# Performance work log

Hardware: AMD Instinct MI355X
Metric: run time of the kernel (lower is better)

The kernel has to match this reference:

```python
"""One inference step of a 2-layer hybrid decoder trunk for a prompt group and a sample group sharing the same weights.

Layer (post-norm, DeepNorm residual scaling, adaLN conditioning):
  u  = x*(1+scale1(c)) + shift1(c)
  [mLSTM heads | dilated-window attention heads] = split(u @ w_in)   (one combined input projection)
  x  = LayerNorm(ALPHA*x + (1+gate1(c)) * (concat(head groups) @ w_out))
  u2 = x*(1+scale2(c)) + shift2(c)
  x  = LayerNorm(ALPHA*x + (1+gate2(c)) * ConvFFN(u2))
ConvFFN: (silu(causal_dwconv3(u2 @ W_g)) * (u2 @ W_v)) @ W_down.

Inputs:
  x_prompt (BATCH, SEQ, D_MODEL), x_sample (DEC_BATCH, DEC_SEQ, D_MODEL)
  cache_k_win, cache_v_win (DEPTH, DEC_BATCH, min(MAX_WINDOW, PAST_LEN), H_A, HEAD_DIM)  rotated keys / values of the last positions
  state_C (DEPTH, DEC_BATCH, H_M, DK_M, DV_M)  stabilised mLSTM matrix memory (stored key-major, C^T)
  state_n (DEPTH, DEC_BATCH, H_M, DK_M), state_m (DEPTH, DEC_BATCH, H_M)
  state_conv (DEPTH, DEC_BATCH, CONV_W-1, D_FF)  last up-projected gate rows of the ConvFFN
  c_prompt (BATCH, D_MODEL), c_sample (DEC_BATCH, D_MODEL), then weights stacked over DEPTH.
Returns tuple:
  y_prompt (BATCH, SEQ, D_MODEL), y_sample (DEC_BATCH, DEC_SEQ, D_MODEL),
  k_win_prompt, v_win_prompt (DEPTH, BATCH, min(MAX_WINDOW, SEQ), H_A, HEAD_DIM),
  C_prompt (DEPTH, BATCH, H_M, DK_M, DV_M), n_prompt (DEPTH, BATCH, H_M, DK_M), m_prompt (DEPTH, BATCH, H_M),
  conv_prompt (DEPTH, BATCH, CONV_W-1, D_FF),
  k_win_sample, v_win_sample (DEPTH, DEC_BATCH, DEC_SEQ, H_A, HEAD_DIM)  (new rows),
  C_sample, n_sample, m_sample (updated states, leading DEC_BATCH), conv_sample (DEPTH, DEC_BATCH, CONV_W-1, D_FF).
"""
import functools
import jax
import jax.numpy as jnp
from jax import lax

D_MODEL = 2048
BATCH = 1
SEQ = 8192
DEPTH = 2
DEC_BATCH = 32
DEC_SEQ = 8
PAST_LEN = 8192

HEAD_DIM = 128
N_HEADS_TOTAL = D_MODEL // HEAD_DIM
H_M = N_HEADS_TOTAL // 2
H_A = N_HEADS_TOTAL - H_M
DK_M = HEAD_DIM // 2
DV_M = HEAD_DIM
MLSTM_CHUNK = 64
DILATIONS = ((128, 1), (512, 4), (2048, 16))
MAX_WINDOW = 2048
ATT_BLOCK = 128
ROPE_THETA = 10000.0
D_FF = 5632
CONV_W = 3
ALPHA = (2 * DEPTH) ** 0.25
BETA = (8 * DEPTH) ** -0.25
LN_EPS = 1e-5
HEAD_NORM_EPS = 1e-6
IN_SIZES = (H_M * DK_M, H_M * DK_M, H_M * DV_M, H_M * DV_M, H_M, H_M,
            H_A * HEAD_DIM, H_A * HEAD_DIM, H_A * HEAD_DIM)
D_IN = sum(IN_SIZES)


def _layer_norm(x, g, b):
    xf = x.astype(jnp.float32)
    mu = jnp.mean(xf, -1, keepdims=True)
    var = jnp.mean(jnp.square(xf - mu), -1, keepdims=True)
    y = (xf - mu) * lax.rsqrt(var + LN_EPS) * g.astype(jnp.float32) + b.astype(jnp.float32)
    return y.astype(x.dtype)


def _rope(x, pos):
    half = HEAD_DIM // 2
    inv = ROPE_THETA ** (-jnp.arange(half, dtype=jnp.float32) / half)
    ang = pos.astype(jnp.float32)[:, None] * inv[None, :]
    cos = jnp.cos(ang)[None, :, None, :]
    sin = jnp.sin(ang)[None, :, None, :]
    xf = x.astype(jnp.float32)
    x1, x2 = xf[..., :half], xf[..., half:]
    return jnp.concatenate([x1 * cos - x2 * sin, x2 * cos + x1 * sin], -1).astype(x.dtype)


def _split_cols(p):
    outs, start = [], 0
    for n in IN_SIZES:
        outs.append(p[..., start:start + n])
        start += n
    return outs


def _project_in(u, w_in, b_gate, pos):
    B, T, _ = u.shape
    f32 = jnp.float32
    qm, km, vm, om, ig, fg, qa, ka, va = _split_cols(u @ w_in)
    qm = qm.reshape(B, T, H_M, DK_M).astype(f32)
    km = km.reshape(B, T, H_M, DK_M).astype(f32) * (DK_M ** -0.5)
    vm = vm.reshape(B, T, H_M, DV_M).astype(f32)
    ig = ig.astype(f32) + b_gate[0].astype(f32)
    lf = jax.nn.log_sigmoid(fg.astype(f32) + b_gate[1].astype(f32))
    qa = _rope(qa.reshape(B, T, H_A, HEAD_DIM), pos)
    ka = _rope(ka.reshape(B, T, H_A, HEAD_DIM), pos)
    va = va.reshape(B, T, H_A, HEAD_DIM)
    return qm, km, vm, om, ig, lf, qa, ka, va


def _mlstm_chunk(carry, inp):
    C0, n0, m0 = carry
    q, k, v, ig, lf = inp
    L = q.shape[1]
    b = jnp.cumsum(lf, axis=1)
    causal = jnp.arange(L)[:, None] >= jnp.arange(L)[None, :]
    dmat = b[:, :, None] - b[:, None] + ig[:, None]
    dmat = jnp.where(causal[None, :, :, None], dmat, -jnp.inf)
    m_inter = b + m0[:, None]
    m = jnp.maximum(m_inter, dmat.max(axis=2))
    w = jnp.exp(dmat - m[:, :, None])
    g = jnp.exp(m_inter - m)
    s = jnp.einsum('bthk,bshk->btsh', q, k) * w
    num = g[..., None] * jnp.einsum('bthk,bhkv->bthv', q, C0) + jnp.einsum('btsh,bshv->bthv', s, v)
    den = g * jnp.einsum('bthk,bhk->bth', q, n0) + s.sum(2)
    h = num / jnp.maximum(jnp.abs(den), jnp.exp(-m))[..., None]
    a = b[:, -1:] - b + ig
    m_end = jnp.maximum(b[:, -1] + m0, a.max(1))
    ws = jnp.exp(a - m_end[:, None])
    g_end = jnp.exp(b[:, -1] + m0 - m_end)
    C1 = g_end[..., None, None] * C0 + jnp.einsum('bsh,bshk,bshv->bhkv', ws, k, v)
    n1 = g_end[..., None] * n0 + jnp.einsum('bsh,bshk->bhk', ws, k)
    return (C1, n1, m_end), h


def _mlstm_prompt(q, k, v, ig, lf):
    B, S = q.shape[:2]
    L = MLSTM_CHUNK
    NC = S // L

    def chunks(x):
        return jnp.moveaxis(x.reshape((B, NC, L) + x.shape[2:]), 1, 0)

    f32 = jnp.float32
    init = (jnp.zeros((B, H_M, DK_M, DV_M), f32), jnp.zeros((B, H_M, DK_M), f32), jnp.zeros((B, H_M), f32))
    state, h = lax.scan(_mlstm_chunk, init, (chunks(q), chunks(k), chunks(v), chunks(ig), chunks(lf)))
    h = jnp.moveaxis(h, 0, 1).reshape(B, S, H_M, DV_M)
    return h, state


def _dilated_branch_prompt(q, k, v, window, dil):
    B, S, H, D = q.shape
    U = S // dil
    nb = -(-U // ATT_BLOCK)
    Up = nb * ATT_BLOCK

    def sub(x):
        return jnp.transpose(x.reshape(B, U, dil, H, D), (0, 2, 1, 3, 4))

    qs = jnp.pad(sub(q), ((0, 0), (0, 0), (0, Up - U), (0, 0), (0, 0))).reshape(B, dil, nb, ATT_BLOCK, H, D)

    def kwin(x):
        xp = jnp.pad(sub(x), ((0, 0), (0, 0), (ATT_BLOCK, Up - U), (0, 0), (0, 0)))
        xp = xp.reshape(B, dil, nb + 1, ATT_BLOCK, H, D)
        return jnp.concatenate([xp[:, :, :-1], xp[:, :, 1:]], axis=3)

    ks, vs = kwin(k), kwin(v)
    s = jnp.einsum('bgnqhd,bgnkhd->bgnhqk', qs, ks)
    qi = jnp.arange(ATT_BLOCK)[:, None]
    ki = jnp.arange(2 * ATT_BLOCK)[None, :]
    dist = qi + ATT_BLOCK - ki
    key_sub = jnp.arange(nb)[:, None, None] * ATT_BLOCK - ATT_BLOCK + ki[None]
    valid = (dist >= 0) & (dist <= window // dil) & (key_sub >= 0)
    s = jnp.where(valid[:, None], s, -jnp.inf)
    m = s.max(-1)
    p = jnp.exp(s - m[..., None])
    den = p.sum(-1)
    num = jnp.einsum('bgnhqk,bgnkhd->bgnqhd', p, vs)

    def unsub(y):
        y = y.reshape((B, dil, Up) + y.shape[4:])[:, :, :U]
        y = jnp.moveaxis(y, 1, 2)
        return y.reshape((B, S) + y.shape[3:])

    return unsub(num), unsub(jnp.swapaxes(m, -1, -2)), unsub(jnp.swapaxes(den, -1, -2))


def _dilated_branch_sample(q, k_all, v_all, window, dil):
    T = q.shape[1]
    n_buf = k_all.shape[1] - T
    J = window // dil + 1
    idx = n_buf + jnp.arange(T)[:, None] - dil * jnp.arange(J)[None, :]
    valid = idx >= 0
    idxc = jnp.maximum(idx, 0)
    kg = k_all[:, idxc]
    vg = v_all[:, idxc]
    s = jnp.einsum('bthd,btjhd->bthj', q, kg)
    s = jnp.where(valid[None, :, None, :], s, -jnp.inf)
    m = s.max(-1)
    p = jnp.exp(s - m[..., None])
    den = p.sum(-1)
    num = jnp.einsum('bthj,btjhd->bthd', p, vg)
    return num, m, den


def _combine(parts):
    M = parts[0][1]
    for _, m, _ in parts[1:]:
        M = jnp.maximum(M, m)
    num, m0, den0 = parts[0]
    w0 = jnp.exp(m0 - M)
    acc_num = w0[..., None] * num
    acc_den = w0 * den0
    for num, m, den in parts[1:]:
        w = jnp.exp(m - M)
        acc_num = acc_num + w[..., None] * num
        acc_den = acc_den + w * den
    return acc_num / acc_den[..., None]


def _mixer_merge(h, om, g_head, att, w_out):
    B, T = h.shape[:2]
    hn = h * lax.rsqrt(jnp.mean(h * h, -1, keepdims=True) + HEAD_NORM_EPS) * g_head.astype(jnp.float32)
    hm = hn.reshape(B, T, H_M * DV_M) * jax.nn.sigmoid(om.astype(jnp.float32))
    cat = jnp.concatenate([hm, att.reshape(B, T, H_A * HEAD_DIM)], -1).astype(w_out.dtype)
    return cat @ w_out


def _conv_ffn(u, buf, w_up, conv_w, conv_b, w_down):
    T = u.shape[1]
    gv = u @ w_up
    g, v = gv[..., :D_FF], gv[..., D_FF:]
    gp = jnp.concatenate([buf.astype(g.dtype), g], axis=1)
    acc = gp[:, 0:T] * conv_w[0]
    for j in range(1, CONV_W):
        acc = acc + gp[:, j:j + T] * conv_w[j]
    a = jax.nn.silu(acc + conv_b) * v
    return a @ w_down, gp[:, T:]


def _prompt_core(qm, km, vm, ig, lf, qa, ka, va):
    S = qm.shape[1]
    h, (C, n, m) = _mlstm_prompt(qm, km, vm, ig, lf)
    q = qa.astype(jnp.float32) * (HEAD_DIM ** -0.5)
    k = ka.astype(jnp.float32)
    v = va.astype(jnp.float32)
    att = _combine([_dilated_branch_prompt(q, k, v, w, d) for (w, d) in DILATIONS])
    wp = min(MAX_WINDOW, S)
    return h, att, (ka[:, S - wp:], va[:, S - wp:], C, n, m)


def _sample_core(qm, km, vm, ig, lf, qa, ka, va, cache_k, cache_v, C0, n0, m0):
    f32 = jnp.float32
    (C, n, m), h = _mlstm_chunk((C0.astype(f32), n0.astype(f32), m0.astype(f32)), (qm, km, vm, ig, lf))
    q = qa.astype(f32) * (HEAD_DIM ** -0.5)
    k_all = jnp.concatenate([cache_k.astype(f32), ka.astype(f32)], axis=1)
    v_all = jnp.concatenate([cache_v.astype(f32), va.astype(f32)], axis=1)
    att = _combine([_dilated_branch_sample(q, k_all, v_all, w, d) for (w, d) in DILATIONS])
    return h, att, (ka, va, C, n, m)


def _trunk_layer(x, c, pos, core, conv_buf, w_ada, b_ada, w_in, b_gate, g_head, w_out,
                 ln1_g, ln1_b, w_up, conv_w, conv_b, w_down, ln2_g, ln2_b):
    mod = (jax.nn.silu(c) @ w_ada + b_ada)[:, None, :]
    sh1, sc1, gt1, sh2, sc2, gt2 = jnp.split(mod, 6, axis=-1)
    u = x * (1 + sc1) + sh1
    qm, km, vm, om, ig, lf, qa, ka, va = _project_in(u, w_in, b_gate, pos)
    h, att, mix_state = core(qm, km, vm, ig, lf, qa, ka, va)
    mix = _mixer_merge(h, om, g_head, att, w_out)
    x = _layer_norm(ALPHA * x + (1 + gt1) * mix, ln1_g, ln1_b)
    u2 = x * (1 + sc2) + sh2
    f, new_buf = _conv_ffn(u2, conv_buf, w_up, conv_w, conv_b, w_down)
    x = _layer_norm(ALPHA * x + (1 + gt2) * f, ln2_g, ln2_b)
    return x, mix_state, new_buf


def setup_inputs(seed: int = 0) -> dict:
    key = jax.random.key(seed)
    ks = jax.random.split(key, 32)
    f32 = jnp.float32

    def nrm(k, shape, s):
        return s * jax.random.normal(k, shape, f32)

    wb = min(MAX_WINDOW, PAST_LEN)
    b_gate = jnp.stack([nrm(ks[0], (DEPTH, H_M), 0.1),
                        jnp.linspace(3.0, 6.0, H_M, dtype=f32)[None, :] + nrm(ks[1], (DEPTH, H_M), 0.1)], axis=1)
    return {
        'x_prompt': nrm(ks[2], (BATCH, SEQ, D_MODEL), 1.0),
        'x_sample': nrm(ks[3], (DEC_BATCH, DEC_SEQ, D_MODEL), 1.0),
        'cache_k_win': nrm(ks[4], (DEPTH, DEC_BATCH, wb, H_A, HEAD_DIM), 1.0),
        'cache_v_win': nrm(ks[5], (DEPTH, DEC_BATCH, wb, H_A, HEAD_DIM), 1.0),
        'state_C': nrm(ks[6], (DEPTH, DEC_BATCH, H_M, DK_M, DV_M), 1.0),
        'state_n': nrm(ks[7], (DEPTH, DEC_BATCH, H_M, DK_M), 1.0),
        'state_m': nrm(ks[8], (DEPTH, DEC_BATCH, H_M), 1.0),
        'state_conv': nrm(ks[9], (DEPTH, DEC_BATCH, CONV_W - 1, D_FF), 1.0),
        'c_prompt': nrm(ks[10], (BATCH, D_MODEL), 1.0),
        'c_sample': nrm(ks[11], (DEC_BATCH, D_MODEL), 1.0),
        'w_ada': nrm(ks[12], (DEPTH, D_MODEL, 6 * D_MODEL), 0.1 * D_MODEL ** -0.5),
        'b_ada': nrm(ks[13], (DEPTH, 6 * D_MODEL), 0.02),
        'w_in': nrm(ks[14], (DEPTH, D_MODEL, D_IN), D_MODEL ** -0.5),
        'b_gate': b_gate,
        'g_head': 1.0 + nrm(ks[15], (DEPTH, H_M, DV_M), 0.02),
        'w_out': nrm(ks[16], (DEPTH, D_MODEL, D_MODEL), BETA * D_MODEL ** -0.5),
        'ln1_g': 1.0 + nrm(ks[17], (DEPTH, D_MODEL), 0.02),
        'ln1_b': nrm(ks[18], (DEPTH, D_MODEL), 0.02),
        'w_up': nrm(ks[19], (DEPTH, D_MODEL, 2 * D_FF), D_MODEL ** -0.5),
        'conv_w': nrm(ks[20], (DEPTH, CONV_W, D_FF), CONV_W ** -0.5),
        'conv_b': nrm(ks[21], (DEPTH, D_FF), 0.02),
        'w_down': nrm(ks[22], (DEPTH, D_FF, D_MODEL), BETA * (2.0 / (D_FF + D_MODEL)) ** 0.5),
        'ln2_g': 1.0 + nrm(ks[23], (DEPTH, D_MODEL), 0.02),
        'ln2_b': nrm(ks[24], (DEPTH, D_MODEL), 0.02),
    }


def reference(x_prompt, x_sample, cache_k_win, cache_v_win, state_C, state_n, state_m, state_conv,
              c_prompt, c_sample, w_ada, b_ada, w_in, b_gate, g_head, w_out, ln1_g, ln1_b,
              w_up, conv_w, conv_b, w_down, ln2_g, ln2_b):
    B, S = x_prompt.shape[:2]
    T = x_sample.shape[1]
    pos_p = jnp.arange(S, dtype=jnp.int32)
    pos_s = PAST_LEN + jnp.arange(T, dtype=jnp.int32)
    xp, xs = x_prompt, x_sample
    kp_l, vp_l, Cp_l, np_l, mp_l, bp_l = [], [], [], [], [], []
    ks_l, vs_l, Cs_l, ns_l, ms_l, bs_l = [], [], [], [], [], []
    for l in range(DEPTH):
        wl = (w_ada[l], b_ada[l], w_in[l], b_gate[l], g_head[l], w_out[l], ln1_g[l], ln1_b[l],
              w_up[l], conv_w[l], conv_b[l], w_down[l], ln2_g[l], ln2_b[l])
        buf0 = jnp.zeros((B, CONV_W - 1, D_FF), xp.dtype)
        xp, (kp, vp, Cp, n_p, mp), bp = _trunk_layer(xp, c_prompt, pos_p, _prompt_core, buf0, *wl)
        core_s = functools.partial(_sample_core, cache_k=cache_k_win[l], cache_v=cache_v_win[l],
                                   C0=state_C[l], n0=state_n[l], m0=state_m[l])
        xs, (ksn, vsn, Cs, n_s, ms), bs = _trunk_layer(xs, c_sample, pos_s, core_s, state_conv[l], *wl)
        kp_l.append(kp); vp_l.append(vp); Cp_l.append(Cp); np_l.append(n_p); mp_l.append(mp); bp_l.append(bp)
        ks_l.append(ksn); vs_l.append(vsn); Cs_l.append(Cs); ns_l.append(n_s); ms_l.append(ms); bs_l.append(bs)
    return (xp, xs,
            jnp.stack(kp_l), jnp.stack(vp_l), jnp.stack(Cp_l), jnp.stack(np_l), jnp.stack(mp_l), jnp.stack(bp_l),
            jnp.stack(ks_l), jnp.stack(vs_l), jnp.stack(Cs_l), jnp.stack(ns_l), jnp.stack(ms_l), jnp.stack(bs_l))
```

## Files before the change

### kernel.hip

```cpp
#include <hip/hip_runtime.h>
#include <cstdio>
#include <cstdint>
namespace pg8 {
#define PG8_LAS __attribute__((address_space(3)))
typedef unsigned short bf16_t;
typedef short bf16x8 __attribute__((ext_vector_type(8)));
typedef float f32x4 __attribute__((ext_vector_type(4)));
typedef unsigned u32x4 __attribute__((ext_vector_type(4)));
constexpr int BM = 256, BK = 64, HALF = 128, HTB = HALF * BK * 2  , STAGE_BYTES = 8 * HTB, NXCD = 8, WGM = 8;

__host__ __device__ __forceinline__ int lds_byte(int r, int c) { const int st = (r >> 4) * 2 + (c >> 5), rr = r & 15, cc = c & 31, ob = rr * 64 + cc * 2; return st * 1024 + (ob ^ (((ob >> 9) & 1) << 5)); }
__host__ __device__ __forceinline__ void stage_rc(int b, int& R, int& C) { const int st = b / 1024, sb = b % 1024, swz = sb ^ (((sb >> 9) & 1) << 5); R = (st >> 1) * 16 + swz / 64; C = (st & 1) * 32 + (swz % 64) / 2; }
__host__ __device__ __forceinline__ int perm32(int rho) { const int n = rho >> 4, i = rho & 15; return 8 * (i >> 2) + 4 * n + (i & 3); }

struct Unit { int pm, pn; };
struct Gemm { const bf16_t* A; const bf16_t* Bt; int M, N, K; };

struct StaticOrder {
    int nM, nN, nwg, G, c;
    __host__ __device__ void init(int M, int N, int G_, int c_) { nM = M / BM; nN = N / BM; nwg = nM * nN; G = G_; c = c_; }
    __host__ __device__ bool next(int i, Unit& u) const {
        const long L = (long)i * G + c; if (L >= nwg) return false;
        int wgid = (int)L; { const int q = nwg / NXCD, r = nwg % NXCD, xcd = wgid % NXCD, off = wgid / NXCD; wgid = (xcd < r ? xcd * (q + 1) : r * (q + 1) + (xcd - r) * q) + off; }
        const int nig = WGM * nN, gid = wgid / nig, fm = gid * WGM, gsz = (nM - fm) < WGM ? (nM - fm) : WGM;
        u.pm = fm + ((wgid % nig) % gsz); u.pn = (wgid % nig) / gsz; return true;
    }
    __device__ __forceinline__ void a_ready(const Unit&) const {}
    __device__ __forceinline__ void done(const Unit&) const {}
};

__device__ __forceinline__ unsigned cvt_pk_bf16(float lo, float hi) { unsigned r; asm volatile("v_cvt_pk_bf16_f32 %0, %1, %2" : "=v"(r) : "v"(lo), "v"(hi)); return r; }
template <class Epi, class Sched, bool ALIGN_EPI = false, bool SP2 = false>
__device__ __forceinline__ void gemm_phase(PG8_LAS unsigned char* lds, const Gemm g, const Sched& S, const Epi& E) {
    int tid_ = threadIdx.x; asm volatile("" : "+v"(tid_));
    const int tid = tid_, wid = __builtin_amdgcn_readfirstlane(tid >> 6), lane = tid & 63, wr = wid >> 2, wc = wid & 3, fr = lane & 15, fq = lane >> 4;
    const int K = g.K, nt = K / BK;
    unsigned voffA[2], voffB[2];
#pragma unroll
    for (int i = 0; i < 2; ++i) { int R, C; stage_rc(tid * 16 + i * 8192, R, C); const int Rb = Epi::PERM ? ((R & ~31) + perm32(R & 31)) : R;
        voffA[i] = (unsigned)(R * K + C) * 2u; voffB[i] = (unsigned)(Rb * K + C) * 2u; }
    const size_t kstep = (size_t)(BK * 2);
    const size_t hstep = (size_t)HALF * K * 2;
    const size_t tstep = 2 * hstep;
    const unsigned ldsw = (unsigned)wid * 1024u;
    const int aoff = lds_byte(wr * 64 + fr, fq * 8), boff = lds_byte(wc * 32 + fr, fq * 8);
#define PG8_SA(b, h) (((b) * 2 + (h)) * HTB)
#define PG8_SB(b, h) ((4 + (b) * 2 + (h)) * HTB)
#define PG8_STAGE(bufoff, gbase, voff) do { _Pragma("unroll") for (int _i = 0; _i < 2; ++_i) \
        __builtin_amdgcn_global_load_lds((const unsigned*)((const char*)(gbase) + (voff)[_i]), (PG8_LAS unsigned*)(lds + (bufoff) + ldsw + _i * 8192), 16, 0, 0); } while (0)
#define PG8_LDA(dst, b, h) do { _Pragma("unroll") for (int m = 0; m < 4; ++m) _Pragma("unroll") for (int k = 0; k < 2; ++k) dst[m][k] = *(const PG8_LAS bf16x8*)(lds + PG8_SA(b, h) + aoff + m * 2048 + k * 1024); } while (0)
#define PG8_LDB(dst, b, h) do { _Pragma("unroll") for (int n = 0; n < 2; ++n) _Pragma("unroll") for (int k = 0; k < 2; ++k) dst[n][k] = *(const PG8_LAS bf16x8*)(lds + PG8_SB(b, h) + boff + n * 2048 + k * 1024); } while (0)
#define PG8_MMA(ai, bj, At, Bt) do { __builtin_amdgcn_s_setprio(1); _Pragma("unroll") for (int m = 0; m < 4; ++m) _Pragma("unroll") for (int n = 0; n < 2; ++n) _Pragma("unroll") for (int k = 0; k < 2; ++k) \
        acc[ai][bj][m][n] = __builtin_amdgcn_mfma_f32_16x16x32_bf16(Bt[n][k], At[m][k], acc[ai][bj][m][n], 0, 0, 0); __builtin_amdgcn_s_setprio(0); } while (0)
#define PG8_WAIT_V(n) asm volatile("s_waitcnt vmcnt(" #n ")" ::: "memory")
#define PG8_WAIT_L(n) asm volatile("s_waitcnt lgkmcnt(" #n ")" ::: "memory")
#define PG8_BAR __builtin_amdgcn_s_barrier()
#define PG8_SCHED __builtin_amdgcn_sched_barrier(0)
    Unit cur, nxt; int ui = 0;
    if (!S.next(0, cur)) return;
    f32x4 acc[2][2][4][2];
#pragma unroll
    for (int a = 0; a < 2; ++a)
#pragma unroll
        for (int b = 0; b < 2; ++b)
#pragma unroll
            for (int m = 0; m < 4; ++m)
#pragma unroll
                for (int n = 0; n < 2; ++n) acc[a][b][m][n] = (f32x4){0.f, 0.f, 0.f, 0.f};
    bf16x8 At[4][2], B0[2][2], B1[2][2];
    const char* cA = (const char*)g.A + (size_t)cur.pm * tstep; const char* cB = (const char*)g.Bt + (size_t)cur.pn * tstep;
    S.a_ready(cur);
    if constexpr (SP2) {
        PG8_STAGE(PG8_SB(0, 0), cB, voffB); PG8_STAGE(PG8_SB(0, 1), cB + hstep, voffB); PG8_STAGE(PG8_SA(0, 0), cA, voffA); PG8_STAGE(PG8_SA(0, 1), cA + hstep, voffA);
        if (wr == 1) PG8_BAR;
        PG8_WAIT_V(2); PG8_BAR;
        PG8_STAGE(PG8_SB(1, 0), cB + kstep, voffB); PG8_STAGE(PG8_SA(1, 0), cA + kstep, voffA); PG8_STAGE(PG8_SB(1, 1), cB + hstep + kstep, voffB);
        PG8_WAIT_V(6); PG8_BAR;
    } else {
        PG8_STAGE(PG8_SB(0, 0), cB, voffB); PG8_STAGE(PG8_SA(0, 0), cA, voffA); PG8_STAGE(PG8_SB(0, 1), cB + hstep, voffB); PG8_STAGE(PG8_SA(0, 1), cA + hstep, voffA);
        if (wr == 1) PG8_BAR;
        PG8_WAIT_V(4); PG8_BAR;
        PG8_STAGE(PG8_SB(1, 0), cB + kstep, voffB); PG8_STAGE(PG8_SA(1, 0), cA + kstep, voffA); PG8_STAGE(PG8_SB(1, 1), cB + hstep + kstep, voffB);
        PG8_WAIT_V(6); PG8_BAR;
    }
    for (;;) {
        const bool has_next = S.next(ui + 1, nxt);
        const char* nA = has_next ? (const char*)g.A + (size_t)nxt.pm * tstep : cA; const char* nB = has_next ? (const char*)g.Bt + (size_t)nxt.pn * tstep : cB;
        for (int t = 0; t < nt; t += 2) {
            const bool last = (t == nt - 2);
            const char* a1 = cA + (size_t)(t + 1) * kstep;
            const char* a2 = last ? nA : cA + (size_t)(t + 2) * kstep; const char* b2 = last ? nB : cB + (size_t)(t + 2) * kstep;
            const char* a3 = a2 + kstep; const char* b3 = b2 + kstep;
            if (last && has_next) S.a_ready(nxt);
            if constexpr (SP2) {
            PG8_LDB(B0, 0, 0); PG8_LDB(B1, 0, 1); PG8_SCHED; PG8_LDA(At, 0, 0); PG8_STAGE(PG8_SA(1, 1), a1 + hstep, voffA);
            PG8_WAIT_V(8); PG8_WAIT_L(0); PG8_BAR; PG8_MMA(0, 0, At, B0); PG8_MMA(0, 1, At, B1); PG8_BAR; PG8_SCHED;
            PG8_LDA(At, 0, 1); PG8_STAGE(PG8_SB(0, 0), b2, voffB); PG8_STAGE(PG8_SB(0, 1), b2 + hstep, voffB); PG8_STAGE(PG8_SA(0, 0), a2, voffA);
            PG8_WAIT_V(8); PG8_WAIT_L(0); PG8_BAR; PG8_MMA(1, 0, At, B0); PG8_MMA(1, 1, At, B1); PG8_BAR; PG8_SCHED;
            PG8_LDB(B0, 1, 0); PG8_LDB(B1, 1, 1); PG8_SCHED; PG8_LDA(At, 1, 0); PG8_STAGE(PG8_SA(0, 1), a2 + hstep, voffA);
            PG8_WAIT_V(8); PG8_WAIT_L(0); PG8_BAR; PG8_MMA(0, 0, At, B0); PG8_MMA(0, 1, At, B1); PG8_BAR; PG8_SCHED;
            PG8_LDA(At, 1, 1); PG8_STAGE(PG8_SB(1, 0), b3, voffB); PG8_STAGE(PG8_SB(1, 1), b3 + hstep, voffB); PG8_STAGE(PG8_SA(1, 0), a3, voffA);
            PG8_WAIT_V(8); PG8_WAIT_L(0); PG8_BAR; PG8_MMA(1, 0, At, B0); PG8_MMA(1, 1, At, B1); PG8_BAR; PG8_SCHED;
            } else {
            PG8_LDB(B0, 0, 0); PG8_SCHED; PG8_LDA(At, 0, 0); PG8_STAGE(PG8_SA(1, 1), a1 + hstep, voffA);
            PG8_WAIT_L(8); PG8_BAR; PG8_WAIT_L(0); PG8_MMA(0, 0, At, B0); PG8_BAR; PG8_SCHED;
            PG8_LDB(B1, 0, 1); PG8_STAGE(PG8_SB(0, 0), b2, voffB);
            PG8_BAR; PG8_WAIT_L(0); PG8_MMA(0, 1, At, B1); PG8_BAR;
            PG8_LDA(At, 0, 1); PG8_STAGE(PG8_SA(0, 0), a2, voffA);
            PG8_BAR; PG8_WAIT_L(0); PG8_MMA(1, 0, At, B0); PG8_BAR; PG8_SCHED;
            PG8_STAGE(PG8_SB(0, 1), b2 + hstep, voffB);
            PG8_WAIT_V(6); PG8_BAR; PG8_MMA(1, 1, At, B1); PG8_BAR;
            PG8_LDB(B0, 1, 0); PG8_SCHED; PG8_LDA(At, 1, 0); PG8_STAGE(PG8_SA(0, 1), a2 + hstep, voffA);
            PG8_WAIT_L(8); PG8_BAR; PG8_WAIT_L(0); PG8_MMA(0, 0, At, B0); PG8_BAR; PG8_SCHED;
            PG8_LDB(B1, 1, 1); PG8_STAGE(PG8_SB(1, 0), b3, voffB);
            PG8_BAR; PG8_WAIT_L(0); PG8_MMA(0, 1, At, B1); PG8_BAR;
            PG8_LDA(At, 1, 1); PG8_STAGE(PG8_SA(1, 0), a3, voffA);
            PG8_BAR; PG8_WAIT_L(0); PG8_MMA(1, 0, At, B0); PG8_BAR; PG8_SCHED;
            PG8_STAGE(PG8_SB(1, 1), b3 + hstep, voffB);
            PG8_WAIT_V(6); PG8_BAR; PG8_MMA(1, 1, At, B1); PG8_BAR;
            }
        }
        if constexpr (ALIGN_EPI) { if (wr == 0) PG8_BAR; }
        if constexpr (!Epi::AFTER_DRAIN) { E(acc, cur, wr, wc, fr, fq); S.done(cur); }
        if (!has_next) break;
#pragma unroll
        for (int a = 0; a < 2; ++a)
#pragma unroll
            for (int b = 0; b < 2; ++b)
#pragma unroll
                for (int m = 0; m < 4; ++m)
#pragma unroll
                    for (int n = 0; n < 2; ++n) acc[a][b][m][n] = (f32x4){0.f, 0.f, 0.f, 0.f};
        cur = nxt; cA = nA; cB = nB; ++ui;
        if constexpr (ALIGN_EPI) { if (wr == 1) PG8_BAR; }
    }
    PG8_WAIT_V(0);
    if constexpr (!ALIGN_EPI) { if (wr == 0) PG8_BAR; }
    PG8_BAR;
    if constexpr (Epi::AFTER_DRAIN) { E.fused(acc, cur, wr, wc, fr, fq, lds, wid, lane); S.done(cur); }
#undef PG8_SA
#undef PG8_SB
#undef PG8_STAGE
#undef PG8_LDA
#undef PG8_LDB
#undef PG8_MMA
#undef PG8_WAIT_V
#undef PG8_WAIT_L
#undef PG8_BAR
#undef PG8_SCHED
}
}

#define DI __device__ __forceinline__
#define GAS __attribute__((address_space(1)))
#define LAS __attribute__((address_space(3)))
typedef unsigned short bf16;
typedef float f32x4 __attribute__((ext_vector_type(4)));
typedef float f32x16 __attribute__((ext_vector_type(16)));
typedef short bf16x8 __attribute__((ext_vector_type(8)));
typedef short s16x4 __attribute__((ext_vector_type(4)));
typedef unsigned u32x4 __attribute__((ext_vector_type(4)));
typedef unsigned u32x2 __attribute__((ext_vector_type(2)));
typedef GAS unsigned gu32;
#define RLX_AGENT __ATOMIC_RELAXED, __HIP_MEMORY_SCOPE_AGENT
#define LDS_WAIT() asm volatile("s_waitcnt lgkmcnt(0)" ::: "memory")
#define VM_WAIT() asm volatile("s_waitcnt vmcnt(0)" ::: "memory")

constexpr int DM = 2048, SEQ = 8192, NSMP = 256, MR = SEQ + NSMP, DFF = 5632, NUP = 2 * DFF, NINP = 6400, DIN = 6160, NMOD = 6 * DM, PW = 6144;
constexpr int NCH = 128, LCH = 64, NHM = 8, NUNIT = NCH * NHM;
constexpr float ALPHA_RES = 1.4142135623730951f;
constexpr float QSCALE = 0.12751743082459868f;
constexpr float LOG2E = 1.4426950408889634f;
constexpr int NWAVES = 8, NTHR = 512;

constexpr size_t O_XP = 0, O_XS = 16777216, O_KP = 17301504, O_VP = 21495808, O_CP = 25690112, O_NP = 25821184, O_MP = 25822208, O_BP = 25822224,
                 O_KS = 25844752, O_VS = 26369040, O_CS = 26893328, O_NS = 31087632, O_MS = 31120400, O_BS = 31120912, O_END = 31841808;

constexpr size_t al256(size_t x) { return (x + 255) & ~(size_t)255; }
constexpr size_t WS_CTL = 0, CTL_ZERO_BYTES = 1u << 20;
constexpr size_t WS_MOD  = CTL_ZERO_BYTES;
constexpr size_t WS_ROPE = WS_MOD  + al256((size_t)2 * 33 * NMOD * 4);
constexpr size_t WS_WIN  = WS_ROPE + al256((size_t)2 * 8200 * 64 * 4);
constexpr size_t WS_WOUT = WS_WIN  + (size_t)2 * NINP * DM * 2;
constexpr size_t WS_WUP  = WS_WOUT + (size_t)2 * DM * DM * 2;
constexpr size_t WS_WDN  = WS_WUP  + (size_t)2 * NUP * DM * 2;
constexpr size_t WS_U    = WS_WDN  + (size_t)2 * DM * DFF * 2;
constexpr size_t WS_P    = WS_U    + (size_t)MR * DM * 2;
constexpr size_t WS_IG   = WS_P    + (size_t)MR * PW * 2;
constexpr size_t WS_LF   = WS_IG   + al256((size_t)MR * 8 * 4);
constexpr size_t WS_SCAL = WS_LF   + al256((size_t)MR * 8 * 4);
constexpr size_t WS_DCT  = WS_SCAL + (size_t)NUNIT * 192 * 4;
constexpr size_t WS_CST  = WS_DCT  + al256((size_t)NUNIT * 129 * 64 * 4);
constexpr size_t WS_MST  = WS_CST  + (size_t)NUNIT * 160 * 64 * 2;
constexpr size_t WS_OPART= WS_MST  + al256((size_t)NUNIT * 4);
constexpr size_t WS_ML   = WS_OPART+ (size_t)3 * SEQ * 1024 * 2;
constexpr size_t WS_CAT  = WS_ML   + (size_t)3 * SEQ * 8 * 2 * 4;
constexpr size_t WS_Y    = WS_CAT  + (size_t)MR * DM * 2;
constexpr size_t WS_XA   = WS_Y    + (size_t)MR * DM * 4;
constexpr size_t WS_XR   = WS_XA   + (size_t)MR * DM * 4;
constexpr size_t WS_GV   = WS_XR   + (size_t)MR * DM * 4;
constexpr size_t WS_ACT  = WS_GV   + (size_t)MR * NUP * 2;
constexpr size_t WS_END  = WS_ACT  + (size_t)MR * DFF * 2;
constexpr int CW_BAR = 4096;

constexpr int RING_BYTES = 131072, LDSCTL_OFF = RING_BYTES, MISC_OFF = LDSCTL_OFF + 320, LDS_BYTES = 147456;

DI unsigned f2bf(float f) { unsigned u = __builtin_bit_cast(unsigned, f); return (u + 0x7fffu + ((u >> 16) & 1u)) >> 16; }
DI unsigned pk2(float lo, float hi) { return f2bf(lo) | (f2bf(hi) << 16); }
DI float bf2f(unsigned b) { return __builtin_bit_cast(float, b << 16); }
DI float bflo(unsigned w) { return __builtin_bit_cast(float, w << 16); }
DI float bfhi(unsigned w) { return __builtin_bit_cast(float, w & 0xffff0000u); }
DI f32x4 ld4(const float* p) { return *(const GAS f32x4*)p; }
DI void st4(float* p, f32x4 v) { *(GAS f32x4*)p = v; }
DI u32x4 ld16(const void* p) { return *(const GAS u32x4*)p; }
DI void st16(void* p, u32x4 v) { *(GAS u32x4*)p = v; }
DI u32x2 ld8(const void* p) { return *(const GAS u32x2*)p; }
DI void st8(void* p, u32x2 v) { *(GAS u32x2*)p = v; }
DI float ldf(const float* p) { return *(const GAS float*)p; }
DI void stf(float* p, float v) { *(GAS float*)p = v; }
DI bf16x8 ldfrag(const bf16* p) { return __builtin_bit_cast(bf16x8, *(const GAS u32x4*)p); }
DI float fexp2(float x) { return __builtin_amdgcn_exp2f(x); }
DI float fexp(float x) { return __builtin_amdgcn_exp2f(x * LOG2E); }
DI float frcp(float x) { return __builtin_amdgcn_rcpf(x); }
DI float sigmoidf_(float x) { return frcp(1.f + fexp(-x)); }
DI float siluf_(float x) { return x * sigmoidf_(x); }
DI int crow(int reg, int h) { return (reg & 3) + 8 * (reg >> 2) + 4 * h; }
DI f32x16 zero16() { f32x16 z; for (int i = 0; i < 16; ++i) z[i] = 0.f; return z; }
#define MFMA32(a, b, c) __builtin_amdgcn_mfma_f32_32x32x16_bf16((a), (b), (c), 0, 0, 0)
DI float wave_sum(float v) {
#pragma unroll
    for (int o = 1; o < 64; o <<= 1) v += __shfl_xor(v, o);
    return v;
}
DI float wave_max(float v) {
#pragma unroll
    for (int o = 1; o < 64; o <<= 1) v = fmaxf(v, __shfl_xor(v, o));
    return v;
}
DI bf16x8 pack_step(const f32x16& x, int s) {
    u32x4 p; p[0] = pk2(x[8 * s], x[8 * s + 1]); p[1] = pk2(x[8 * s + 2], x[8 * s + 3]); p[2] = pk2(x[8 * s + 4], x[8 * s + 5]); p[3] = pk2(x[8 * s + 6], x[8 * s + 7]);
    return __builtin_bit_cast(bf16x8, p);
}
DI bf16x8 tr_pair(unsigned tile, int pitch, int s0, int s1, int cbase, int lane) {
    const int i = lane & 15, q = i >> 2, p = i & 3, cb = (lane >> 4) & 1;
    const unsigned a0 = tile + (unsigned)((s0 + q) * pitch + (cbase + 16 * cb + 4 * p) * 2);
    const unsigned a1 = tile + (unsigned)((s1 + q) * pitch + (cbase + 16 * cb + 4 * p) * 2);
    s16x4 lo, hi;
    asm volatile("ds_read_b64_tr_b16 %0, %2\n\tds_read_b64_tr_b16 %1, %3\n\ts_waitcnt lgkmcnt(0)" : "=&v"(lo), "=&v"(hi) : "v"(a0), "v"(a1) : "memory");
    return __builtin_shufflevector(lo, hi, 0, 1, 2, 3, 4, 5, 6, 7);
}

DI int mod_row(int row) { return row < SEQ ? 0 : 1 + ((row - SEQ) >> 3); }

DI int win_src_col(int nb) {
    const int n0 = nb * 32;
    if (n0 < 3072) return n0;
    if (n0 < 5120) {
        const int which = (n0 - 3072) / 1024, rel = (n0 - 3072) % 1024, tile = rel / 256, j0 = rel % 256;
        const int bj = j0 / 128, h2 = (j0 % 128) / 64, ib = (j0 % 64) / 32;
        return 3088 + which * 1024 + (2 * tile + h2) * 128 + bj * 64 + 32 * ib;
    }
    if (n0 < 6144) return 5136 + (n0 - 5120);
    if (n0 == 6144) return 3072;
    return 0;
}
DI void transpose_item(const float* W, int N, int K, bf16* WT, int drow0, int scol0, int k0, LAS float* scr, int lane) {
#pragma unroll 8
    for (int i = 0; i < 32; ++i) { const int kk = 2 * i + (lane >> 5); scr[kk * 33 + (lane & 31)] = ldf(W + (size_t)(k0 + kk) * N + scol0 + (lane & 31)); }
    LDS_WAIT();
    const int c = lane & 7;
#pragma unroll
    for (int j = 0; j < 4; ++j) { const int n = (lane >> 3) + 8 * j; const LAS float* s = scr + (8 * c) * 33 + n;
        u32x4 o; o.x = pk2(s[0 * 33], s[1 * 33]); o.y = pk2(s[2 * 33], s[3 * 33]); o.z = pk2(s[4 * 33], s[5 * 33]); o.w = pk2(s[6 * 33], s[7 * 33]);
        st16(WT + (size_t)(drow0 + n) * K + k0 + 8 * c, o); }
    LDS_WAIT();
}
constexpr int IT_IN = 32 * 200, IT_OUT = 32 * 64, IT_UP = 32 * 352, IT_DN = 88 * 64, IT_LAYER = IT_IN + IT_OUT + IT_UP + IT_DN;

DI void p0_weights(const float* w_in, const float* w_out, const float* w_up, const float* w_down, unsigned char* ws, LAS unsigned char* lds, int gw, int ngw, int wave, int lane) {
    LAS float* scr = (LAS float*)(lds + wave * 16384);
    for (int it = gw; it < 2 * IT_LAYER; it += ngw) {
        const int l = it / IT_LAYER; int r = it % IT_LAYER;
        if (r < IT_IN) { const int kb = r / 200, nb = r % 200;
            transpose_item(w_in + (size_t)l * DM * DIN, DIN, DM, (bf16*)(ws + WS_WIN) + (size_t)l * NINP * DM, nb * 32, win_src_col(nb), kb * 64, scr, lane); continue; }
        r -= IT_IN;
        if (r < IT_OUT) { const int kb = r / 64, nb = r % 64;
            transpose_item(w_out + (size_t)l * DM * DM, DM, DM, (bf16*)(ws + WS_WOUT) + (size_t)l * DM * DM, nb * 32, nb * 32, kb * 64, scr, lane); continue; }
        r -= IT_OUT;
        if (r < IT_UP) { const int kb = r / 352, nb = r % 352;
            transpose_item(w_up + (size_t)l * DM * NUP, NUP, DM, (bf16*)(ws + WS_WUP) + (size_t)l * NUP * DM, nb * 32, nb * 32, kb * 64, scr, lane); continue; }
        r -= IT_UP;
        { const int kb = r / 64, nb = r % 64;
            transpose_item(w_down + (size_t)l * DFF * DM, DM, DFF, (bf16*)(ws + WS_WDN) + (size_t)l * DM * DFF, nb * 32, nb * 32, kb * 64, scr, lane); }
    }
}
DI void p0_rope(float* cosT, float* sinT, int gt, int ngt) {
    for (int e = gt; e < 8200 * 64; e += ngt) {
        const int pos = e >> 6, i = e & 63;
        double inv = 1.0;
        if (i & 1) inv *= 0.8659643233600653;
        if (i & 2) inv *= 0.7498942093324559;
        if (i & 4) inv *= 0.5623413251903491;
        if (i & 8) inv *= 0.31622776601683794;
        if (i & 16) inv *= 0.1;
        if (i & 32) inv *= 0.01;
        double rev = (double)pos * inv * 0.15915494309189535;
        rev = rev - __builtin_rint(rev);
        const float fr = (float)rev;
        stf(cosT + e, __builtin_amdgcn_cosf(fr)); stf(sinT + e, __builtin_amdgcn_sinf(fr));
    }
}
DI void p0_mod(const float* c_prompt, const float* c_sample, const float* w_ada, const float* b_ada, float* MOD, LAS unsigned char* lds, int bid, int G, int tid, int wave, int lane) {
    LAS float* cpl = (LAS float*)(lds + 65536);
    LAS float* red = (LAS float*)(lds + 65536 + 8192);
    const int h = lane >> 5, r31 = lane & 31, kbase = 256 * wave;
    for (int i = tid; i < DM; i += NTHR) cpl[i] = siluf_(ldf(c_prompt + i));
    __syncthreads();
    for (int item = bid; item < 768; item += G) {
        const int l = item / 384, n0 = (item % 384) * 32;
        const float* W = w_ada + (size_t)l * DM * NMOD + n0 + r31;
        f32x16 acc = zero16(); float pacc = 0.f;
#pragma unroll 4
        for (int ks = 0; ks < 16; ++ks) { const int k0 = kbase + 16 * ks + 8 * h; float w[8];
#pragma unroll
            for (int j = 0; j < 8; ++j) w[j] = ldf(W + (size_t)(k0 + j) * NMOD);
            const float* cp = c_sample + (size_t)r31 * DM + k0; const f32x4 ca = ld4(cp), cb = ld4(cp + 4);
            u32x4 pa; pa.x = pk2(siluf_(ca.x), siluf_(ca.y)); pa.y = pk2(siluf_(ca.z), siluf_(ca.w)); pa.z = pk2(siluf_(cb.x), siluf_(cb.y)); pa.w = pk2(siluf_(cb.z), siluf_(cb.w));
            u32x4 p; p.x = pk2(w[0], w[1]); p.y = pk2(w[2], w[3]); p.z = pk2(w[4], w[5]); p.w = pk2(w[6], w[7]);
            acc = MFMA32(__builtin_bit_cast(bf16x8, pa), __builtin_bit_cast(bf16x8, p), acc);
            const LAS f32x4* cq = (const LAS f32x4*)(cpl + k0); const f32x4 c0 = cq[0], c1 = cq[1];
            pacc += c0.x * w[0] + c0.y * w[1] + c0.z * w[2] + c0.w * w[3] + c1.x * w[4] + c1.y * w[5] + c1.z * w[6] + c1.w * w[7]; }
        pacc += __shfl_xor(pacc, 32);
#pragma unroll
        for (int reg = 0; reg < 16; ++reg) red[(wave * 33 + 1 + crow(reg, h)) * 32 + r31] = acc[reg];
        if (h == 0) red[(wave * 33) * 32 + r31] = pacc;
        __syncthreads();
        for (int i = tid; i < 33 * 32; i += NTHR) { const int r = i >> 5, c = i & 31; float s = 0.f;
#pragma unroll
            for (int w = 0; w < 8; ++w) s += red[(w * 33 + r) * 32 + c];
            stf(MOD + ((size_t)l * 33 + r) * NMOD + n0 + c, s + ldf(b_ada + (size_t)l * NMOD + n0 + c)); }
        __syncthreads();
    }
}
DI void modulate_row(const float* xrow, const float* sh, const float* sc, bf16* urow, int lane) {
#pragma unroll
    for (int j = 0; j < 8; ++j) { const int col = 4 * lane + 256 * j; const f32x4 v = ld4(xrow + col), a = ld4(sc + col), b = ld4(sh + col);
        u32x2 o; o.x = pk2(v.x * (1.f + a.x) + b.x, v.y * (1.f + a.y) + b.y); o.y = pk2(v.z * (1.f + a.z) + b.z, v.w * (1.f + a.w) + b.w); st8(urow + col, o); }
}
DI void ln_row(const float* yrow, const float* g, const float* b, float* xo, const float* sh, const float* sc, bf16* urow, int lane) {
    f32x4 v[8]; float s = 0.f;
#pragma unroll
    for (int j = 0; j < 8; ++j) { v[j] = ld4(yrow + 4 * lane + 256 * j); s += (v[j].x + v[j].y) + (v[j].z + v[j].w); }
    const float mean = wave_sum(s) * (1.f / DM); float s2 = 0.f;
#pragma unroll
    for (int j = 0; j < 8; ++j) { v[j] = v[j] - mean; s2 += (v[j].x * v[j].x + v[j].y * v[j].y) + (v[j].z * v[j].z + v[j].w * v[j].w); }
    const float rstd = 1.f / sqrtf(wave_sum(s2) * (1.f / DM) + 1e-5f);
#pragma unroll
    for (int j = 0; j < 8; ++j) { const int col = 4 * lane + 256 * j; const f32x4 gg = ld4(g + col), bb = ld4(b + col); const f32x4 o = v[j] * rstd * gg + bb; st4(xo + col, o);
        if (urow) { const f32x4 a = ld4(sc + col), c = ld4(sh + col); u32x2 w; w.x = pk2(o.x * (1.f + a.x) + c.x, o.y * (1.f + a.y) + c.y); w.y = pk2(o.z * (1.f + a.z) + c.z, o.w * (1.f + a.w) + c.w); st8(urow + col, w); } }
}
#define XB_TMO      128
#define XB_XCNT(j)  (256  + 64 * (j))
#define XB_XSUB(j)  (1280 + 64 * (j))
#define XB_XGEN(j)  (2304 + 64 * (j))
#define XB_TOP      3328
#define XB_TOPGEN   3392
#define XCD_BAR_WORDS 3456
#define XB_SPIN_CAP (1u << 18)

__device__ __forceinline__ unsigned xb_ld(unsigned* p)              { return __hip_atomic_load(p, __ATOMIC_RELAXED, __HIP_MEMORY_SCOPE_AGENT); }
__device__ __forceinline__ unsigned xb_add(unsigned* p, unsigned v) { return __hip_atomic_fetch_add(p, v, __ATOMIC_RELAXED, __HIP_MEMORY_SCOPE_AGENT); }
__device__ __forceinline__ unsigned xb_xcc_id() { return (unsigned)__builtin_amdgcn_s_getreg((3 << 11) | 20) & 0xFu; }
#define XB_SPIN(cond, bar) do { unsigned _sp = 0; while (cond) { __builtin_amdgcn_s_sleep(1); \
    if ((++_sp & 255u) == 0u) { if (xb_ld(&(bar)[XB_TMO])) break; if (_sp > XB_SPIN_CAP) { atomicAdd(&(bar)[XB_TMO], 1u); break; } } } } while (0)

struct XcdBarrier {
    unsigned* bar; unsigned x;
    volatile LAS unsigned* st;
};

__device__ __forceinline__ XcdBarrier xcd_barrier_post(unsigned* bar, volatile LAS unsigned* st) {
    XcdBarrier b; b.bar = bar; b.x = xb_xcc_id(); b.st = st;
    if (threadIdx.x == 0) (void)xb_add(&bar[XB_XCNT(b.x)], 1u);
    return b;
}
__device__ __forceinline__ void xcd_barrier_complete(unsigned* bar, unsigned x, unsigned& nloc, unsigned& nx) {
    const unsigned G = gridDim.x * gridDim.y * gridDim.z;
    unsigned sum, cnt, mine, sp = 0u;
    for (;;) {
        sum = 0u; cnt = 0u; mine = 0u;
#pragma unroll
        for (unsigned j = 0; j < 16; ++j) { const unsigned c = xb_ld(&bar[XB_XCNT(j)]); sum += c; cnt += (c > 0u) ? 1u : 0u; mine = (j == x) ? c : mine; }
        if (sum == G) break;
        __builtin_amdgcn_s_sleep(1);
        if ((++sp & 255u) == 0u) { if (xb_ld(&bar[XB_TMO])) break; if (sp > XB_SPIN_CAP) { atomicAdd(&bar[XB_TMO], 1u); break; } }
    }
    nloc = mine > 0u ? mine : 1u; nx = cnt > 0u ? cnt : 1u;
}

__device__ __forceinline__ void xcd_barrier(const XcdBarrier& b) {
    asm volatile("s_waitcnt vmcnt(0)" ::: "memory");
    __syncthreads();
    if (threadIdx.x == 0) {
        unsigned* bar = b.bar;
        __builtin_amdgcn_s_waitcnt(0);
        unsigned nloc = b.st[0], nx = b.st[1];
        if (nloc == 0u) { xcd_barrier_complete(bar, b.x, nloc, nx); b.st[0] = nloc; b.st[1] = nx; }
        const unsigned old = xb_add(&bar[XB_XSUB(b.x)], 1u);
        const unsigned gen = old / nloc;
        if (old + 1u == (gen + 1u) * nloc) {
            __builtin_amdgcn_fence(__ATOMIC_RELEASE, "agent");
            asm volatile("s_waitcnt vmcnt(0)" ::: "memory");
            const unsigned og = xb_add(&bar[XB_TOP], 1u);
            const unsigned tg = og / nx;
            if (og + 1u == (tg + 1u) * nx) xb_add(&bar[XB_TOPGEN], 1u);
            else XB_SPIN(xb_ld(&bar[XB_TOPGEN]) == tg, bar);
            __builtin_amdgcn_fence(__ATOMIC_ACQUIRE, "agent");
            xb_add(&bar[XB_XGEN(b.x)], 1u);
            asm volatile("s_waitcnt vmcnt(0)" ::: "memory");
        } else {
            XB_SPIN(xb_ld(&bar[XB_XGEN(b.x)]) == gen, bar);
            __builtin_amdgcn_fence(__ATOMIC_ACQUIRE, "agent");
            asm volatile("s_waitcnt vmcnt(0)" ::: "memory");
        }
    }
    __syncthreads();
}

DI u32x4 pack8(f32x4 a, f32x4 b) { u32x4 w; w.x = pg8::cvt_pk_bf16(a[0], a[1]); w.y = pg8::cvt_pk_bf16(a[2], a[3]); w.z = pg8::cvt_pk_bf16(b[0], b[1]); w.w = pg8::cvt_pk_bf16(b[2], b[3]); return w; }
DI float logsigmoidf_(float v) { const float e = fexp(-fabsf(v)); return fminf(v, 0.f) - __logf(1.f + e); }

struct EpiIn {
    static constexpr bool PERM = true, AFTER_DRAIN = false;
    unsigned char* wsb; float* outb; const float* bgate; int l;
    DI void operator()(const f32x4 (&acc)[2][2][4][2], const pg8::Unit& u, int wr, int wc, int fr, int fq) const {
        bf16* P = (bf16*)(wsb + WS_P); float* IG = (float*)(wsb + WS_IG); float* LF = (float*)(wsb + WS_LF); const float* cosT = (const float*)(wsb + WS_ROPE); const float* sinT = cosT + 8200 * 64;
        float* kp = outb + O_KP + (size_t)l * 2048 * 1024; float* vp = outb + O_VP + (size_t)l * 2048 * 1024; float* ks = outb + O_KS + (size_t)l * NSMP * 1024; float* vs = outb + O_VS + (size_t)l * NSMP * 1024;
        const int pn = u.pn, rowb = u.pm * 256 + wr * 64 + fr;
        if (pn < 12 || (pn >= 20 && pn < 24)) {
            const float sc = (pn == 2 || pn == 3) ? 0.125f : 1.f;
            const int colP = (pn < 12 ? pn * 256 : 5120 + (pn - 20) * 256) + wc * 32 + 8 * fq;
#pragma unroll
            for (int ai = 0; ai < 2; ++ai)
#pragma unroll
                for (int m = 0; m < 4; ++m) { const int row = rowb + ai * 128 + m * 16; bf16* rp = P + (size_t)row * PW + colP;
                    float* o = nullptr;
                    if (pn >= 20) { if (row >= SEQ) o = vs + (size_t)(row - SEQ) * 1024; else if (row >= SEQ - 2048) o = vp + (size_t)(row - (SEQ - 2048)) * 1024; }
#pragma unroll
                    for (int bj = 0; bj < 2; ++bj) { st16(rp + bj * 128, pack8(acc[ai][bj][m][0] * sc, acc[ai][bj][m][1] * sc));
                        if (o) { float* oc = o + (pn - 20) * 256 + bj * 128 + wc * 32 + 8 * fq; st4(oc, acc[ai][bj][m][0]); st4(oc + 4, acc[ai][bj][m][1]); } } }
        } else if (pn < 20) {
            const bool isq = pn < 16; const int tile = (pn - 12) & 3, head = 2 * tile + (wc >> 1), i0 = 32 * (wc & 1) + 8 * fq;
            const float qs = isq ? QSCALE : 1.f;
            const int colP = (isq ? 3072 : 4096) + head * 128 + i0;
#pragma unroll
            for (int ai = 0; ai < 2; ++ai)
#pragma unroll
                for (int m = 0; m < 4; ++m) { const int row = rowb + ai * 128 + m * 16; const int pos = row < SEQ ? row : SEQ + ((row - SEQ) & 7);
                    const f32x4 c0 = ld4(cosT + pos * 64 + i0), c1 = ld4(cosT + pos * 64 + i0 + 4), s0 = ld4(sinT + pos * 64 + i0), s1 = ld4(sinT + pos * 64 + i0 + 4);
                    const f32x4 x1a = acc[ai][0][m][0], x1b = acc[ai][0][m][1], x2a = acc[ai][1][m][0], x2b = acc[ai][1][m][1];
                    const f32x4 o1a = (x1a * c0 - x2a * s0) * qs, o1b = (x1b * c1 - x2b * s1) * qs, o2a = (x2a * c0 + x1a * s0) * qs, o2b = (x2b * c1 + x1b * s1) * qs;
                    bf16* rp = P + (size_t)row * PW + colP; st16(rp, pack8(o1a, o1b)); st16(rp + 64, pack8(o2a, o2b));
                    if (!isq) { float* o = nullptr; if (row >= SEQ) o = ks + (size_t)(row - SEQ) * 1024; else if (row >= SEQ - 2048) o = kp + (size_t)(row - (SEQ - 2048)) * 1024;
                        if (o) { o += head * 128 + i0; st4(o, o1a); st4(o + 4, o1b); st4(o + 64, o2a); st4(o + 68, o2b); } }
                    asm volatile("" ::: "memory"); }
        } else {
            if (wc == 0 && fq < 2) {
#pragma unroll
                for (int ai = 0; ai < 2; ++ai)
#pragma unroll
                    for (int m = 0; m < 4; ++m) { const int row = rowb + ai * 128 + m * 16;
#pragma unroll
                        for (int n = 0; n < 2; ++n)
#pragma unroll
                            for (int e = 0; e < 4; ++e) { const int hd = 4 * n + e; const float v = acc[ai][0][m][n][e] + ldf(bgate + fq * 8 + hd);
                                if (fq == 0) stf(IG + (size_t)row * 8 + hd, v); else stf(LF + (size_t)row * 8 + hd, logsigmoidf_(v)); } }
            }
        }
    }
};
struct EpiRes {
    static constexpr bool PERM = false, AFTER_DRAIN = false;
    float* Y; const float* resP; const float* resS; const float* gate;
    DI void operator()(const f32x4 (&acc)[2][2][4][2], const pg8::Unit& u, int wr, int wc, int fr, int fq) const {
        const int rowb = u.pm * 256 + wr * 64 + fr, col0 = u.pn * 256 + wc * 32 + 4 * fq;
#pragma unroll
        for (int ai = 0; ai < 2; ++ai)
#pragma unroll
            for (int m = 0; m < 4; ++m) { const int row = rowb + ai * 128 + m * 16;
                const float* res = row < SEQ ? resP + (size_t)row * DM : resS + (size_t)(row - SEQ) * DM; const float* gp = gate + (size_t)mod_row(row) * NMOD; float* yp = Y + (size_t)row * DM;
#pragma unroll
                for (int bj = 0; bj < 2; ++bj)
#pragma unroll
                    for (int n = 0; n < 2; ++n) { const int col = col0 + bj * 128 + n * 16; const f32x4 r = ld4(res + col), g = ld4(gp + col);
                        st4(yp + col, r * ALPHA_RES + (g + 1.f) * acc[ai][bj][m][n]); }
                asm volatile("" ::: "memory"); }
    }
};
struct EpiUp {
    static constexpr bool PERM = true, AFTER_DRAIN = false;
    bf16* GV; float* bp; float* bs;
    DI void operator()(const f32x4 (&acc)[2][2][4][2], const pg8::Unit& u, int wr, int wc, int fr, int fq) const {
        const int rowb = u.pm * 256 + wr * 64 + fr, colb = u.pn * 256 + wc * 32 + 8 * fq;
#pragma unroll
        for (int ai = 0; ai < 2; ++ai)
#pragma unroll
            for (int m = 0; m < 4; ++m) { const int row = rowb + ai * 128 + m * 16; bf16* rp = GV + (size_t)row * NUP + colb;
                float* o = nullptr;
                if (u.pn < 22) { if (row < SEQ) { if (row >= SEQ - 2) o = bp + (size_t)(row - (SEQ - 2)) * DFF; } else { const int t = (row - SEQ) & 7; if (t >= 6) o = bs + ((size_t)((row - SEQ) >> 3) * 2 + (t - 6)) * DFF; } }
#pragma unroll
                for (int bj = 0; bj < 2; ++bj) { st16(rp + bj * 128, pack8(acc[ai][bj][m][0], acc[ai][bj][m][1]));
                    if (o) { st4(o + colb + bj * 128, acc[ai][bj][m][0]); st4(o + colb + bj * 128 + 4, acc[ai][bj][m][1]); } } }
    }
};

constexpr int VPITCH = 272, KPITCH = 144;

DI void attn_prompt_unit(const bf16* P, bf16* OP, float* ML, int u, LAS unsigned char* lds, unsigned ldsbase, int wave, int lane) {
    const int br = u >> 8, rem = u & 255, head = rem >> 5, blk = rem & 31;
    const int ld = 2 * br;
    const int sb = blk * 8 + wave, nbl = 8 - ld;
    const int r = sb >> nbl, u0 = (sb & ((1 << nbl) - 1)) << 5;
    const int r31 = lane & 31, h = lane >> 5;
    const unsigned vt = ldsbase + (unsigned)wave * (32 * VPITCH); LAS unsigned char* vtp = lds + wave * (32 * VPITCH);
    const int tokq = ((u0 + r31) << ld) + r;
    bf16x8 Qf[8];
    { const bf16* qp = P + (size_t)tokq * PW + 3072 + head * 128 + 8 * h;
#pragma unroll
      for (int ks = 0; ks < 8; ++ks) Qf[ks] = ldfrag(qp + 16 * ks); }
    f32x16 O[4];
#pragma unroll
    for (int d = 0; d < 4; ++d) O[d] = zero16();
    float mrun = -1e30f, lrun = 0.f;
    for (int jt = 0; jt < 5; ++jt) {
        const int ub = u0 - 128 + 32 * jt;
        if (ub < 0) continue;
        const bf16* kp = P + (size_t)(((ub + r31) << ld) + r) * PW + 4096 + head * 128 + 8 * h;
        bf16x8 Kf[8];
#pragma unroll
        for (int ks = 0; ks < 8; ++ks) Kf[ks] = ldfrag(kp + 16 * ks);
        u32x4 vst[8];
#pragma unroll
        for (int i = 0; i < 8; ++i) { const int row = 4 * i + (lane >> 4), ch = lane & 15; vst[i] = ld16(P + (size_t)(((ub + row) << ld) + r) * PW + 5120 + head * 128 + ch * 8); }
        f32x16 S = zero16();
#pragma unroll
        for (int ks = 0; ks < 8; ++ks) S = MFMA32(Kf[ks], Qf[ks], S);
#pragma unroll
        for (int i = 0; i < 8; ++i) { const int row = 4 * i + (lane >> 4), ch = lane & 15; *(LAS u32x4*)(vtp + row * VPITCH + ch * 16) = vst[i]; }
        float tmax = -INFINITY;
#pragma unroll
        for (int reg = 0; reg < 16; ++reg) { const int kk = crow(reg, h); const bool ok = (jt == 0) ? (kk >= r31) : ((jt == 4) ? (kk <= r31) : true);
            S[reg] = ok ? S[reg] : -INFINITY; tmax = fmaxf(tmax, S[reg]); }
        tmax = fmaxf(tmax, __shfl_xor(tmax, 32));
        const float mnew = fmaxf(mrun, tmax), alpha = fexp2(mrun - mnew); mrun = mnew;
        float psum = 0.f;
#pragma unroll
        for (int reg = 0; reg < 16; ++reg) { S[reg] = fexp2(S[reg] - mnew); psum += S[reg]; }
        psum += __shfl_xor(psum, 32);
        lrun = lrun * alpha + psum;
#pragma unroll
        for (int d = 0; d < 4; ++d) O[d] = O[d] * alpha;
        const bf16x8 P0 = pack_step(S, 0), P1 = pack_step(S, 1);
        LDS_WAIT();
#pragma unroll
        for (int d = 0; d < 4; ++d) {
            const bf16x8 A0 = tr_pair(vt, VPITCH, 4 * h, 8 + 4 * h, 32 * d, lane);
            O[d] = MFMA32(A0, P0, O[d]);
            const bf16x8 A1 = tr_pair(vt, VPITCH, 16 + 4 * h, 24 + 4 * h, 32 * d, lane);
            O[d] = MFMA32(A1, P1, O[d]);
        }
    }
    const float inv = 1.f / lrun;
    bf16* op = OP + ((size_t)br * SEQ + tokq) * 1024 + head * 128;
#pragma unroll
    for (int d = 0; d < 4; ++d)
#pragma unroll
        for (int g = 0; g < 4; ++g) { u32x2 w; w.x = pk2(O[d][4 * g] * inv, O[d][4 * g + 1] * inv); w.y = pk2(O[d][4 * g + 2] * inv, O[d][4 * g + 3] * inv); st8(op + 32 * d + 8 * g + 4 * h, w); }
    if (h == 0) { float* mp = ML + (((size_t)br * SEQ + tokq) * 8 + head) * 2; stf(mp, mrun); stf(mp + 1, lrun); }
}

DI void mlstm_m1_item(const bf16* P, const float* IG, const float* LF, float* SCAL, float* DCT, int it, LAS unsigned char* lds, unsigned ldsbase, int wave, int lane) {
    const int half = wave >> 2, wq = wave & 3, unit = it * 2 + half, c = unit >> 3, hd = unit & 7, row0 = c * LCH;
    const int hoff = half * 32768;
    LAS unsigned char* Vt = lds + hoff; LAS unsigned char* Kt = lds + hoff + 64 * VPITCH; LAS float* sc = (LAS float*)(lds + hoff + 64 * VPITCH + 64 * KPITCH);
    const int r31 = lane & 31, h = lane >> 5, t256 = wq * 64 + lane;
    if (wq == 0) {
        const float lf = ldf(LF + (size_t)(row0 + lane) * 8 + hd), ig = ldf(IG + (size_t)(row0 + lane) * 8 + hd);
        float b = lf;
#pragma unroll
        for (int o = 1; o < 64; o <<= 1) { const float t = __shfl_up(b, o); if (lane >= o) b += t; }
        const float d = ig - b; float pm = d;
#pragma unroll
        for (int o = 1; o < 64; o <<= 1) { const float t = __shfl_up(pm, o); if (lane >= o) pm = fmaxf(pm, t); }
        const float pm63 = __shfl(pm, 63);
        sc[lane] = fexp(d - pm63);
        float* sp = SCAL + (size_t)unit * 192; stf(sp + lane, b); stf(sp + 64 + lane, d); stf(sp + 128 + lane, pm);
    }
#pragma unroll
    for (int i = 0; i < 4; ++i) { const int id = i * 256 + t256, row = id >> 4, ch = id & 15;
        *(LAS u32x4*)(Vt + row * VPITCH + ch * 16) = ld16(P + (size_t)(row0 + row) * PW + 1024 + hd * 128 + ch * 8); }
    __syncthreads();
#pragma unroll
    for (int i = 0; i < 2; ++i) { const int id = i * 256 + t256, row = id >> 3, ch = id & 7; const float w = sc[row];
        const u32x4 kv = ld16(P + (size_t)(row0 + row) * PW + 512 + hd * 64 + ch * 8); u32x4 o;
        o.x = pk2(bflo(kv.x) * w, bfhi(kv.x) * w); o.y = pk2(bflo(kv.y) * w, bfhi(kv.y) * w); o.z = pk2(bflo(kv.z) * w, bfhi(kv.z) * w); o.w = pk2(bflo(kv.w) * w, bfhi(kv.w) * w);
        *(LAS u32x4*)(Kt + row * KPITCH + ch * 16) = o; }
    __syncthreads();
    f32x16 a0 = zero16(), a1 = zero16();
    const unsigned vtb = ldsbase + hoff, ktb = ldsbase + hoff + 64 * VPITCH;
#pragma unroll
    for (int ks = 0; ks < 4; ++ks) {
        const bf16x8 A = tr_pair(vtb, VPITCH, 16 * ks + 8 * h, 16 * ks + 8 * h + 4, 32 * wq, lane);
        const bf16x8 B0 = tr_pair(ktb, KPITCH, 16 * ks + 8 * h, 16 * ks + 8 * h + 4, 0, lane);
        const bf16x8 B1 = tr_pair(ktb, KPITCH, 16 * ks + 8 * h, 16 * ks + 8 * h + 4, 32, lane);
        a0 = MFMA32(A, B0, a0); a1 = MFMA32(A, B1, a1);
    }
    float* dp = DCT + (size_t)unit * (129 * 64);
#pragma unroll
    for (int reg = 0; reg < 16; ++reg) { const int dv = 32 * wq + crow(reg, h); stf(dp + dv * 64 + r31, a0[reg]); stf(dp + dv * 64 + 32 + r31, a1[reg]); }
    if (wq == 1) { float s = 0.f;
#pragma unroll 8
        for (int r = 0; r < 64; ++r) s += bf2f(*(const LAS unsigned short*)(Kt + r * KPITCH + lane * 2));
        stf(dp + 128 * 64 + lane, s); }
    __syncthreads();
}

DI void mlstm_m2(const float* SCAL, const float* DCT, bf16* CST, float* MST, float* outC, float* outN, float* outM, int e) {
    const int hd = e / 8256, idx = e % 8256;
    float C = 0.f, m = 0.f;
#pragma unroll 4
    for (int c = 0; c < NCH; ++c) {
        const int unit = c * 8 + hd;
        const float Bc = ldf(SCAL + (size_t)unit * 192 + 63), pmc = ldf(SCAL + (size_t)unit * 192 + 191), Ac = Bc + pmc;
        const float dc = ldf(DCT + (size_t)unit * 8256 + idx);
        const float mn = fmaxf(Bc + m, Ac), f1 = fexp(Bc + m - mn), f2 = fexp(Ac - mn);
        *(GAS unsigned short*)(CST + (size_t)unit * (160 * 64) + idx) = (unsigned short)f2bf(C);
        if (idx == 0) stf(MST + unit, m);
        C = f1 * C + f2 * dc; m = mn;
    }
    const int row = idx >> 6, dk = idx & 63;
    if (row < 128) stf(outC + (size_t)hd * 8192 + dk * 128 + row, C); else stf(outN + hd * 64 + dk, C);
    if (idx == 0) stf(outM + hd, m);
}
DI void attn_combine(const bf16* OP, const float* ML, bf16* CAT, int e) {
    const int tok = e >> 7, c8 = e & 127, head = c8 >> 4;
    float m[3], l[3];
#pragma unroll
    for (int b = 0; b < 3; ++b) { const float* mp = ML + (((size_t)b * SEQ + tok) * 8 + head) * 2; m[b] = ldf(mp); l[b] = ldf(mp + 1); }
    const float M = fmaxf(m[0], fmaxf(m[1], m[2]));
    float w[3], ws = 0.f;
#pragma unroll
    for (int b = 0; b < 3; ++b) { w[b] = fexp2(m[b] - M) * l[b]; ws += w[b]; }
    const float inv = 1.f / ws; float o[8];
#pragma unroll
    for (int j = 0; j < 8; ++j) o[j] = 0.f;
#pragma unroll
    for (int b = 0; b < 3; ++b) { const u32x4 v = ld16(OP + ((size_t)b * SEQ + tok) * 1024 + c8 * 8); const float wb = w[b] * inv;
        o[0] += wb * bflo(v.x); o[1] += wb * bfhi(v.x); o[2] += wb * bflo(v.y); o[3] += wb * bfhi(v.y); o[4] += wb * bflo(v.z); o[5] += wb * bfhi(v.z); o[6] += wb * bflo(v.w); o[7] += wb * bfhi(v.w); }
    u32x4 r; r.x = pk2(o[0], o[1]); r.y = pk2(o[2], o[3]); r.z = pk2(o[4], o[5]); r.w = pk2(o[6], o[7]);
    st16(CAT + (size_t)tok * DM + 1024 + c8 * 8, r);
}

DI void mlstm_m3_item(const bf16* P, const float* SCAL, const bf16* CST, const float* MST, const float* ghead, bf16* CAT, int it, LAS unsigned char* lds, unsigned ldsbase, int wave, int lane) {
    const int slot = wave >> 1, tw = wave & 1, unit = it * 4 + slot, c = unit >> 3, hd = unit & 7, row0 = c * LCH;
    const int r31 = lane & 31, h = lane >> 5, t = 32 * tw + r31;
    LAS unsigned char* Vt = lds + slot * (64 * VPITCH); const unsigned vtb = ldsbase + slot * (64 * VPITCH);
    { const int t128 = tw * 64 + lane;
#pragma unroll
      for (int i = 0; i < 8; ++i) { const int id = i * 128 + t128, row = id >> 4, ch = id & 15;
          *(LAS u32x4*)(Vt + row * VPITCH + ch * 16) = ld16(P + (size_t)(row0 + row) * PW + 1024 + hd * 128 + ch * 8); } }
    const float* sp = SCAL + (size_t)unit * 192;
    const float mc = ldf(MST + unit), bt = ldf(sp + t), pmt = ldf(sp + 128 + t);
    const float Mt = fmaxf(mc, pmt), gt = fexp(mc - Mt);
    bf16x8 Qf[4], Qg[4];
    { const bf16* qp = P + (size_t)(row0 + t) * PW + hd * 64 + 8 * h;
#pragma unroll
      for (int ks = 0; ks < 4; ++ks) { const u32x4 q = ld16(qp + 16 * ks); Qf[ks] = __builtin_bit_cast(bf16x8, q); u32x4 g;
          g.x = pk2(bflo(q.x) * gt, bfhi(q.x) * gt); g.y = pk2(bflo(q.y) * gt, bfhi(q.y) * gt); g.z = pk2(bflo(q.z) * gt, bfhi(q.z) * gt); g.w = pk2(bflo(q.w) * gt, bfhi(q.w) * gt); Qg[ks] = __builtin_bit_cast(bf16x8, g); } }
    f32x16 acc[5];
#pragma unroll
    for (int d = 0; d < 5; ++d) acc[d] = zero16();
    { const bf16* cp = CST + (size_t)unit * (160 * 64) + (size_t)r31 * 64 + 8 * h;
#pragma unroll
      for (int d = 0; d < 5; ++d)
#pragma unroll
          for (int ks = 0; ks < 4; ++ks) acc[d] = MFMA32(ldfrag(cp + d * 32 * 64 + 16 * ks), Qg[ks], acc[d]); }
    __syncthreads();
    float rowsum = 0.f;
    for (int st = 0; st <= tw; ++st) {
        const bf16* kp = P + (size_t)(row0 + 32 * st + r31) * PW + 512 + hd * 64 + 8 * h;
        f32x16 S = zero16();
#pragma unroll
        for (int ks = 0; ks < 4; ++ks) S = MFMA32(ldfrag(kp + 16 * ks), Qf[ks], S);
#pragma unroll
        for (int g = 0; g < 4; ++g) { const f32x4 dv = ld4(sp + 64 + 32 * st + 8 * g + 4 * h);
#pragma unroll
            for (int e = 0; e < 4; ++e) { const int kk = 8 * g + 4 * h + e; const bool ok = (st < tw) || (kk <= r31);
                const float p = ok ? S[4 * g + e] * fexp(dv[e] - Mt) : 0.f; S[4 * g + e] = p; rowsum += p; } }
        const bf16x8 P0 = pack_step(S, 0), P1 = pack_step(S, 1);
#pragma unroll
        for (int d = 0; d < 4; ++d) {
            const bf16x8 A0 = tr_pair(vtb, VPITCH, 32 * st + 4 * h, 32 * st + 8 + 4 * h, 32 * d, lane);
            acc[d] = MFMA32(A0, P0, acc[d]);
            const bf16x8 A1 = tr_pair(vtb, VPITCH, 32 * st + 16 + 4 * h, 32 * st + 24 + 4 * h, 32 * d, lane);
            acc[d] = MFMA32(A1, P1, acc[d]);
        }
    }
    rowsum += __shfl_xor(rowsum, 32);
    const float qn = __shfl(acc[4][0], r31);
    const float den = qn + rowsum, dn = fmaxf(fabsf(den), fexp(-(bt + Mt))), inv = 1.f / dn;
    float ss = 0.f;
#pragma unroll
    for (int d = 0; d < 4; ++d)
#pragma unroll
        for (int reg = 0; reg < 16; ++reg) { acc[d][reg] *= inv; ss += acc[d][reg] * acc[d][reg]; }
    ss += __shfl_xor(ss, 32);
    const float rn = 1.f / sqrtf(ss * (1.f / 128.f) + 1e-6f);
    const bf16* omp = P + (size_t)(row0 + t) * PW + 2048 + hd * 128; bf16* cp = CAT + (size_t)(row0 + t) * DM + hd * 128;
#pragma unroll
    for (int d = 0; d < 4; ++d)
#pragma unroll
        for (int g = 0; g < 4; ++g) { const int dv0 = 32 * d + 8 * g + 4 * h; const f32x4 gh = ld4(ghead + hd * 128 + dv0); const u32x2 om = ld8(omp + dv0);
            const float o0 = acc[d][4 * g] * rn * gh.x * sigmoidf_(bflo(om.x)), o1 = acc[d][4 * g + 1] * rn * gh.y * sigmoidf_(bfhi(om.x));
            const float o2 = acc[d][4 * g + 2] * rn * gh.z * sigmoidf_(bflo(om.y)), o3 = acc[d][4 * g + 3] * rn * gh.w * sigmoidf_(bfhi(om.y));
            u32x2 w; w.x = pk2(o0, o1); w.y = pk2(o2, o3); st8(cp + dv0, w); }
    __syncthreads();
}

DI void sample_mlstm_unit(const bf16* P, const float* IG, const float* LF, const float* C0g, const float* n0g, const float* m0g, const float* ghead, bf16* CAT,
                          float* outC, float* outN, float* outM, int b, int hd, LAS unsigned char* lds, int tid, int wave, int lane) {
    LAS float* q = (LAS float*)lds;
    LAS float* k = q + 512;
    LAS float* v = k + 512;
    LAS float* S = v + 1024;
    LAS float* sb = S + 64;
    LAS float* sd = sb + 8;
    LAS float* sM = sd + 8;
    LAS float* sg = sM + 8;
    LAS float* sqn = sg + 8;
    LAS float* sdi = sqn + 8;
    LAS float* sss = sdi + 8;
    LAS float* skw = sss + 16;
    const int R0 = SEQ + 8 * b;
    { const int t = tid >> 6, dk = tid & 63;
      q[tid] = bf2f(*(const GAS unsigned short*)(P + (size_t)(R0 + t) * PW + hd * 64 + dk));
      k[tid] = bf2f(*(const GAS unsigned short*)(P + (size_t)(R0 + t) * PW + 512 + hd * 64 + dk));
#pragma unroll
      for (int i = 0; i < 2; ++i) { const int e = tid + 512 * i, tt = e >> 7, dv = e & 127; v[e] = bf2f(*(const GAS unsigned short*)(P + (size_t)(R0 + tt) * PW + 1024 + hd * 128 + dv)); } }
    const float m0 = ldf(m0g);
    if (wave == 0) {
        const int tt = lane & 7;
        const float lf = ldf(LF + (size_t)(R0 + tt) * 8 + hd), ig = ldf(IG + (size_t)(R0 + tt) * 8 + hd);
        float bb = lf;
#pragma unroll
        for (int o = 1; o < 8; o <<= 1) { const float x = __shfl_up(bb, o, 8); if (tt >= o) bb += x; }
        const float d = ig - bb; float pm = d;
#pragma unroll
        for (int o = 1; o < 8; o <<= 1) { const float x = __shfl_up(pm, o, 8); if (tt >= o) pm = fmaxf(pm, x); }
        if (lane < 8) { const float M = fmaxf(m0, pm); sb[tt] = bb; sd[tt] = d; sM[tt] = M; sg[tt] = fexp(m0 - M); }
    }
    __syncthreads();
    if (tid < 64) { const int t = tid >> 3, s = tid & 7; float a = 0.f;
#pragma unroll 8
        for (int dk = 0; dk < 64; ++dk) a += q[t * 64 + dk] * k[s * 64 + dk];
        S[tid] = (s <= t) ? a * fexp(sd[s] - sM[t]) : 0.f;
    } else if (tid < 128) { const int i = tid - 64, t = i >> 3, part = i & 7; float a = 0.f;
#pragma unroll
        for (int j = 0; j < 8; ++j) a += q[t * 64 + part * 8 + j] * ldf(n0g + part * 8 + j);
        a += __shfl_xor(a, 1); a += __shfl_xor(a, 2); a += __shfl_xor(a, 4);
        if (part == 0) sqn[t] = a;
    }
    { const int s = tid >> 6, dk = tid & 63; skw[tid] = fexp(sd[s] - sM[7]) * k[s * 64 + dk]; }
    __syncthreads();
    if (tid < 8) { float rs = 0.f;
#pragma unroll
        for (int s = 0; s < 8; ++s) rs += S[tid * 8 + s];
        const float den = sg[tid] * sqn[tid] + rs; sdi[tid] = 1.f / fmaxf(fabsf(den), fexp(-(sb[tid] + sM[tid]))); }
    __syncthreads();
    const int dv = tid & 127, tq = tid >> 7;
    float a0 = 0.f, a1 = 0.f;
#pragma unroll 8
    for (int dk = 0; dk < 64; ++dk) { const float c = ldf(C0g + dk * 128 + dv); a0 += q[tq * 64 + dk] * c; a1 += q[(tq + 4) * 64 + dk] * c; }
    float vv[8];
#pragma unroll
    for (int s = 0; s < 8; ++s) vv[s] = v[s * 128 + dv];
    float n0_ = sg[tq] * a0, n1_ = sg[tq + 4] * a1;
#pragma unroll
    for (int s = 0; s < 8; ++s) { n0_ += S[tq * 8 + s] * vv[s]; n1_ += S[(tq + 4) * 8 + s] * vv[s]; }
    const float h0 = n0_ * sdi[tq], h1 = n1_ * sdi[tq + 4];
    const float p0 = wave_sum(h0 * h0), p1 = wave_sum(h1 * h1);
    if (lane == 0) { sss[tq * 2 + (wave & 1)] = p0; sss[(tq + 4) * 2 + (wave & 1)] = p1; }
    __syncthreads();
    { const float r0 = 1.f / sqrtf((sss[tq * 2] + sss[tq * 2 + 1]) * (1.f / 128.f) + 1e-6f), r1 = 1.f / sqrtf((sss[(tq + 4) * 2] + sss[(tq + 4) * 2 + 1]) * (1.f / 128.f) + 1e-6f);
      const float gh = ldf(ghead + hd * 128 + dv);
      const float om0 = bf2f(*(const GAS unsigned short*)(P + (size_t)(R0 + tq) * PW + 2048 + hd * 128 + dv)), om1 = bf2f(*(const GAS unsigned short*)(P + (size_t)(R0 + tq + 4) * PW + 2048 + hd * 128 + dv));
      *(GAS unsigned short*)(CAT + (size_t)(R0 + tq) * DM + hd * 128 + dv) = (unsigned short)f2bf(h0 * r0 * gh * sigmoidf_(om0));
      *(GAS unsigned short*)(CAT + (size_t)(R0 + tq + 4) * DM + hd * 128 + dv) = (unsigned short)f2bf(h1 * r1 * gh * sigmoidf_(om1)); }
    const float gend = sg[7];
#pragma unroll 4
    for (int j = 0; j < 16; ++j) { const int dk = 16 * tq + j; float c = gend * ldf(C0g + dk * 128 + dv);
#pragma unroll
        for (int s = 0; s < 8; ++s) c += skw[s * 64 + dk] * vv[s];
        stf(outC + dk * 128 + dv, c); }
    if (tid < 64) { float n = gend * ldf(n0g + tid);
#pragma unroll
        for (int s = 0; s < 8; ++s) n += skw[s * 64 + tid];
        stf(outN + tid, n); }
    if (tid == 0) stf(outM, sb[7] + sM[7]);
    __syncthreads();
}

DI void sample_attn_unit(const bf16* P, const float* ck, const float* cv, bf16* CAT, int b, int head, LAS unsigned char* lds, int wave, int lane) {
    LAS float* sc = (LAS float*)lds + wave * 136;
    const int t = wave, half = lane >> 5, r31 = lane & 31, R0 = SEQ + 8 * b;
    f32x4 q;
    { const u32x2 w = ld8(P + (size_t)(R0 + t) * PW + 3072 + head * 128 + 4 * r31); q.x = bflo(w.x); q.y = bfhi(w.x); q.z = bflo(w.y); q.w = bfhi(w.y); }
    float Mr = -1e30f, Lr = 0.f; f32x4 Ar = {0.f, 0.f, 0.f, 0.f};
    const float* ckb = ck + (size_t)b * 2048 * 1024 + head * 128 + 4 * r31; const float* cvb = cv + (size_t)b * 2048 * 1024 + head * 128 + 4 * r31;
    for (int br = 0; br < 3; ++br) {
        const int ld = 2 * br;
#pragma unroll 5
        for (int jj = 0; jj < 65; ++jj) { const int j = 2 * jj + half; const bool ok = j <= 128; const int idx = 2048 + t - ((ok ? j : 0) << ld);
            f32x4 kv;
            if (idx >= 2048) { const u32x2 w = ld8(P + (size_t)(R0 + idx - 2048) * PW + 4096 + head * 128 + 4 * r31); kv.x = bflo(w.x); kv.y = bfhi(w.x); kv.z = bflo(w.y); kv.w = bfhi(w.y); }
            else kv = ld4(ckb + (size_t)idx * 1024);
            float s = q.x * kv.x + q.y * kv.y + q.z * kv.z + q.w * kv.w;
            s += __shfl_xor(s, 1); s += __shfl_xor(s, 2); s += __shfl_xor(s, 4); s += __shfl_xor(s, 8); s += __shfl_xor(s, 16);
            if (r31 == 0 && ok) sc[j] = s; }
        LDS_WAIT();
        float s0 = sc[lane], s1 = sc[64 + lane], s2 = (lane == 0) ? sc[128] : -INFINITY;
        const float m = wave_max(fmaxf(s0, fmaxf(s1, s2)));
        s0 = fexp2(s0 - m); s1 = fexp2(s1 - m); s2 = fexp2(s2 - m);
        const float l = wave_sum(s0 + s1 + s2);
        sc[lane] = s0; sc[64 + lane] = s1; if (lane == 0) sc[128] = s2;
        LDS_WAIT();
        f32x4 acc = {0.f, 0.f, 0.f, 0.f};
#pragma unroll 5
        for (int jj = 0; jj < 65; ++jj) { const int j = 2 * jj + half; const bool ok = j <= 128; const int idx = 2048 + t - ((ok ? j : 0) << ld);
            f32x4 vv;
            if (idx >= 2048) { const u32x2 w = ld8(P + (size_t)(R0 + idx - 2048) * PW + 5120 + head * 128 + 4 * r31); vv.x = bflo(w.x); vv.y = bfhi(w.x); vv.z = bflo(w.y); vv.w = bfhi(w.y); }
            else vv = ld4(cvb + (size_t)idx * 1024);
            const float p = ok ? sc[ok ? j : 0] : 0.f;
            acc += vv * p; }
        acc.x += __shfl_xor(acc.x, 32); acc.y += __shfl_xor(acc.y, 32); acc.z += __shfl_xor(acc.z, 32); acc.w += __shfl_xor(acc.w, 32);
        const float Mn = fmaxf(Mr, m), fa = fexp2(Mr - Mn), fb = fexp2(m - Mn);
        Ar = Ar * fa + acc * fb; Lr = Lr * fa + l * fb; Mr = Mn;
        LDS_WAIT();
    }
    if (half == 0) { const float inv = 1.f / Lr; u32x2 w; w.x = pk2(Ar.x * inv, Ar.y * inv); w.y = pk2(Ar.z * inv, Ar.w * inv);
        st8(CAT + (size_t)(R0 + t) * DM + 1024 + head * 128 + 4 * r31, w); }
}

DI void conv_task(const bf16* GV, bf16* ACT, const float* cw, const float* cb, const float* sconv, int e) {
    int row0, nrows, cg; f32x4 gm2[2], gm1[2];
    if (e < 256 * 704) { const int rc = e / 704; cg = e % 704; row0 = rc * 32; nrows = 32;
        if (rc == 0) { gm2[0] = gm2[1] = gm1[0] = gm1[1] = (f32x4){0.f, 0.f, 0.f, 0.f}; }
        else { const u32x4 a = ld16(GV + (size_t)(row0 - 2) * NUP + cg * 8), b = ld16(GV + (size_t)(row0 - 1) * NUP + cg * 8);
            gm2[0] = (f32x4){bflo(a.x), bfhi(a.x), bflo(a.y), bfhi(a.y)}; gm2[1] = (f32x4){bflo(a.z), bfhi(a.z), bflo(a.w), bfhi(a.w)};
            gm1[0] = (f32x4){bflo(b.x), bfhi(b.x), bflo(b.y), bfhi(b.y)}; gm1[1] = (f32x4){bflo(b.z), bfhi(b.z), bflo(b.w), bfhi(b.w)}; }
    } else { const int e2 = e - 256 * 704, bb = e2 / 704; cg = e2 % 704; row0 = SEQ + 8 * bb; nrows = 8;
        const float* s0 = sconv + ((size_t)bb * 2) * DFF + cg * 8;
        gm2[0] = ld4(s0); gm2[1] = ld4(s0 + 4); gm1[0] = ld4(s0 + DFF); gm1[1] = ld4(s0 + DFF + 4); }
    const int c0 = cg * 8;
    const f32x4 w0a = ld4(cw + c0), w0b = ld4(cw + c0 + 4), w1a = ld4(cw + DFF + c0), w1b = ld4(cw + DFF + c0 + 4), w2a = ld4(cw + 2 * DFF + c0), w2b = ld4(cw + 2 * DFF + c0 + 4);
    const f32x4 ba = ld4(cb + c0), bb4 = ld4(cb + c0 + 4);
    for (int r = 0; r < nrows; ++r) { const size_t ro = (size_t)(row0 + r) * NUP + c0;
        const u32x4 gw = ld16(GV + ro), vw = ld16(GV + ro + DFF);
        const f32x4 g0 = {bflo(gw.x), bfhi(gw.x), bflo(gw.y), bfhi(gw.y)}, g1 = {bflo(gw.z), bfhi(gw.z), bflo(gw.w), bfhi(gw.w)};
        const f32x4 v0 = {bflo(vw.x), bfhi(vw.x), bflo(vw.y), bfhi(vw.y)}, v1 = {bflo(vw.z), bfhi(vw.z), bflo(vw.w), bfhi(vw.w)};
        const f32x4 x0 = gm2[0] * w0a + gm1[0] * w1a + g0 * w2a + ba, x1 = gm2[1] * w0b + gm1[1] * w1b + g1 * w2b + bb4;
        u32x4 o; o.x = pk2(siluf_(x0.x) * v0.x, siluf_(x0.y) * v0.y); o.y = pk2(siluf_(x0.z) * v0.z, siluf_(x0.w) * v0.w);
        o.z = pk2(siluf_(x1.x) * v1.x, siluf_(x1.y) * v1.y); o.w = pk2(siluf_(x1.z) * v1.z, siluf_(x1.w) * v1.w);
        st16(ACT + (size_t)(row0 + r) * DFF + c0, o);
        gm2[0] = gm1[0]; gm2[1] = gm1[1]; gm1[0] = g0; gm1[1] = g1; }
}

#ifndef MK_SPLIT
#define MK_SPLIT 0
#endif
constexpr int N_PHASES = 22;
struct Args { const float* in[24]; float* out; unsigned char* ws; int ph_lo, ph_hi, li, pad; };

typedef const Args __attribute__((address_space(4)))* KArgs;
__global__ void __launch_bounds__(NTHR, 2) mk_fwd(Args a) {
    extern __shared__ __attribute__((aligned(16))) unsigned char lds_raw[];
    LAS unsigned char* lds = (LAS unsigned char*)lds_raw;
    const unsigned ldsbase = (unsigned)(size_t)lds_raw;
    const int tid = threadIdx.x, lane = tid & 63, wave = __builtin_amdgcn_readfirstlane(tid >> 6);
    const int G = gridDim.x, bid = blockIdx.x;
    volatile LAS unsigned* MISC = (volatile LAS unsigned*)(lds + MISC_OFF);
    for (int u = tid; u < (LDS_BYTES - LDSCTL_OFF) / 4; u += NTHR) ((LAS unsigned*)(lds + LDSCTL_OFF))[u] = 0u;
    __syncthreads();
    unsigned char* const ws = a.ws; float* const out0 = a.out;
    const KArgs ka0 = (KArgs)__builtin_amdgcn_kernarg_segment_ptr();
    XcdBarrier bar = xcd_barrier_post((unsigned*)ws + CW_BAR + a.li * XCD_BAR_WORDS, MISC + 8);
    const int lo = a.ph_lo, hi = a.ph_hi;
#ifndef MK_MASK
#define MK_MASK 0xFFFFFFFFu
#endif
#ifndef MK_P0
#define MK_P0 7
#endif
#ifndef MK_P3
#define MK_P3 15
#endif
#define RUN(k) (lo <= (k) && (k) < hi)
#define EN(j) ((MK_MASK >> (j)) & 1u)
#define SEAM(k) do { if (RUN(k) && RUN((k) + 1)) xcd_barrier(bar); } while (0)
#define PH() int ln = lane, td = tid; unsigned char* wsl = ws; float* out = out0; KArgs ka = ka0; asm volatile("" : "+v"(ln), "+v"(td), "+s"(wsl), "+s"(out), "+s"(ka)); \
             const int gw = bid * NWAVES + wave, ngw = G * NWAVES, gt = bid * NTHR + td, ngt = G * NTHR; (void)ln; (void)td; (void)gw; (void)ngw; (void)gt; (void)ngt; (void)out; (void)ka
#define W_(T, off) ((T*)(wsl + (off)))
#define IN_(k) (ka->in[k])

    if (EN(0) && RUN(0)) {
        if (MK_P0 & 1) { PH(); p0_mod(IN_(8), IN_(9), IN_(10), IN_(11), W_(float, WS_MOD), lds, bid, G, td, wave, ln); }
        if (MK_P0 & 2) { PH(); p0_rope(W_(float, WS_ROPE), W_(float, WS_ROPE) + 8200 * 64, gt, ngt); }
        if (MK_P0 & 4) { PH(); p0_weights(IN_(12), IN_(15), IN_(18), IN_(21), wsl, lds, gw, ngw, wave, ln); }
    }
    SEAM(0);
    if (EN(1) && RUN(1)) { PH(); const float* xp = IN_(0); const float* xs = IN_(1);
        for (int row = gw; row < MR; row += ngw) { const float* x = row < SEQ ? xp + (size_t)row * DM : xs + (size_t)(row - SEQ) * DM; const float* mr = W_(float, WS_MOD) + (size_t)mod_row(row) * NMOD;
            modulate_row(x, mr, mr + DM, W_(bf16, WS_U) + (size_t)row * DM, ln); }
    }
    SEAM(1);
    for (int l = 0; l < 2; ++l) {
        const int pb = 2 + 10 * l;
        if (EN(2) && RUN(pb + 0)) { PH();
            pg8::Gemm g{W_(bf16, WS_U), W_(bf16, WS_WIN) + (size_t)l * NINP * DM, MR, NINP, DM}; pg8::StaticOrder S; S.init(MR, NINP, G, bid);
            EpiIn E{wsl, out, IN_(13) + l * 16, l};
            pg8::gemm_phase<EpiIn, pg8::StaticOrder, true, true>(lds, g, S, E);
        }
        SEAM(pb + 0);
        if (EN(3) && RUN(pb + 1)) {
            if (MK_P3 & 1) { PH(); for (int u = bid; u < 768; u += G) attn_prompt_unit(W_(bf16, WS_P), W_(bf16, WS_OPART), W_(float, WS_ML), u, lds, ldsbase, wave, ln); }
            __syncthreads();
            if (MK_P3 & 2) { PH(); for (int it = bid; it < NUNIT / 2; it += G) mlstm_m1_item(W_(bf16, WS_P), W_(float, WS_IG), W_(float, WS_LF), W_(float, WS_SCAL), W_(float, WS_DCT), it, lds, ldsbase, wave, ln); }
            if (MK_P3 & 4) { PH(); for (int u = bid; u < 256; u += G) { const int b = u >> 3, hd = u & 7; const size_t so = ((size_t)(l * 32 + b) * 8 + hd);
                sample_mlstm_unit(W_(bf16, WS_P), W_(float, WS_IG), W_(float, WS_LF), IN_(4) + so * 8192, IN_(5) + so * 64, IN_(6) + so, IN_(14) + l * 1024, W_(bf16, WS_CAT), out + O_CS + so * 8192, out + O_NS + so * 64, out + O_MS + so, b, hd, lds, td, wave, ln); } }
            if (MK_P3 & 8) { PH(); for (int u = bid; u < 256; u += G) { const int b = u >> 3, hd = u & 7;
                sample_attn_unit(W_(bf16, WS_P), IN_(2) + (size_t)l * 32 * 2048 * 1024, IN_(3) + (size_t)l * 32 * 2048 * 1024, W_(bf16, WS_CAT), b, hd, lds, wave, ln); } }
            __syncthreads();
        }
        SEAM(pb + 1);
        if (EN(4) && RUN(pb + 2)) { PH();
            if (gt < 8 * 8256) mlstm_m2(W_(float, WS_SCAL), W_(float, WS_DCT), W_(bf16, WS_CST), W_(float, WS_MST), out + O_CP + (size_t)l * 65536, out + O_NP + (size_t)l * 512, out + O_MP + (size_t)l * 8, gt);
            else if (ngt > 8 * 8256) { for (int e = gt - 8 * 8256; e < SEQ * 128; e += ngt - 8 * 8256) attn_combine(W_(bf16, WS_OPART), W_(float, WS_ML), W_(bf16, WS_CAT), e); }
        }
        SEAM(pb + 2);
        if (EN(5) && RUN(pb + 3)) { PH(); for (int it = bid; it < NUNIT / 4; it += G) mlstm_m3_item(W_(bf16, WS_P), W_(float, WS_SCAL), W_(bf16, WS_CST), W_(float, WS_MST), IN_(14) + l * 1024, W_(bf16, WS_CAT), it, lds, ldsbase, wave, ln); }
        SEAM(pb + 3);
        if (EN(6) && RUN(pb + 4)) { PH();
            pg8::Gemm g{W_(bf16, WS_CAT), W_(bf16, WS_WOUT) + (size_t)l * DM * DM, MR, DM, DM}; pg8::StaticOrder S; S.init(MR, DM, G, bid);
            EpiRes E{W_(float, WS_Y), l == 0 ? IN_(0) : W_(float, WS_XR), l == 0 ? IN_(1) : W_(float, WS_XR) + (size_t)SEQ * DM, W_(float, WS_MOD) + (size_t)l * 33 * NMOD + 2 * DM};
            pg8::gemm_phase<EpiRes, pg8::StaticOrder, true, true>(lds, g, S, E);
        }
        SEAM(pb + 4);
        if (EN(7) && RUN(pb + 5)) { PH(); const float* lg = IN_(16) + l * DM; const float* lb = IN_(17) + l * DM;
            for (int row = gw; row < MR; row += ngw) { const float* mr = W_(float, WS_MOD) + ((size_t)l * 33 + mod_row(row)) * NMOD;
                ln_row(W_(float, WS_Y) + (size_t)row * DM, lg, lb, W_(float, WS_XA) + (size_t)row * DM, mr + 3 * DM, mr + 4 * DM, W_(bf16, WS_U) + (size_t)row * DM, ln); }
        }
        SEAM(pb + 5);
        if (EN(8) && RUN(pb + 6)) { PH();
            pg8::Gemm g{W_(bf16, WS_U), W_(bf16, WS_WUP) + (size_t)l * NUP * DM, MR, NUP, DM}; pg8::StaticOrder S; S.init(MR, NUP, G, bid);
            EpiUp E{W_(bf16, WS_GV), out + O_BP + (size_t)l * 2 * DFF, out + O_BS + (size_t)l * 32 * 2 * DFF};
            pg8::gemm_phase<EpiUp, pg8::StaticOrder, true, true>(lds, g, S, E);
        }
        SEAM(pb + 6);
        if (EN(9) && RUN(pb + 7)) { PH(); const float* cw = IN_(19) + (size_t)l * 3 * DFF; const float* cb = IN_(20) + (size_t)l * DFF; const float* sc = IN_(7) + (size_t)l * 32 * 2 * DFF;
            for (int e = gt; e < (256 + 32) * 704; e += ngt) conv_task(W_(bf16, WS_GV), W_(bf16, WS_ACT), cw, cb, sc, e); }
        SEAM(pb + 7);
        if (EN(10) && RUN(pb + 8)) { PH();
            pg8::Gemm g{W_(bf16, WS_ACT), W_(bf16, WS_WDN) + (size_t)l * DM * DFF, MR, DM, DFF}; pg8::StaticOrder S; S.init(MR, DM, G, bid);
            EpiRes E{W_(float, WS_Y), W_(float, WS_XA), W_(float, WS_XA) + (size_t)SEQ * DM, W_(float, WS_MOD) + (size_t)l * 33 * NMOD + 5 * DM};
            pg8::gemm_phase<EpiRes, pg8::StaticOrder, true, true>(lds, g, S, E);
        }
        SEAM(pb + 8);
        if (EN(11) && RUN(pb + 9)) { PH(); const float* lg = IN_(22) + l * DM; const float* lb = IN_(23) + l * DM; float* xo = l == 0 ? W_(float, WS_XR) : out + O_XP;
            for (int row = gw; row < MR; row += ngw) { const float* mr = W_(float, WS_MOD) + (size_t)(33 + mod_row(row)) * NMOD;
                ln_row(W_(float, WS_Y) + (size_t)row * DM, lg, lb, xo + (size_t)row * DM, mr, mr + DM, l == 0 ? W_(bf16, WS_U) + (size_t)row * DM : (bf16*)nullptr, ln); }
        }
        SEAM(pb + 9);
    }
#undef RUN
#undef SEAM
}

extern "C" void kernel_launch(void* const* d_in, const int* in_sizes, int n_in, void* d_out, int out_size, void* d_ws, size_t ws_size, hipStream_t stream) {
    static int grid = 0;
    if (grid == 0) {
        if (n_in != 24 || out_size != (int)O_END || ws_size < WS_END) { fprintf(stderr, "kernel_launch: unexpected shapes: n_in %d out %d ws %zu (need %zu)\n", n_in, out_size, ws_size, (size_t)WS_END); grid = -1; return; }
        int dev = 0, cus = 0, per_cu = 0;
        if (hipGetDevice(&dev) != hipSuccess || hipDeviceGetAttribute(&cus, hipDeviceAttributeMultiprocessorCount, dev) != hipSuccess) { fprintf(stderr, "kernel_launch: device query failed\n"); grid = -1; return; }
        if (hipFuncSetAttribute((const void*)mk_fwd, hipFuncAttributeMaxDynamicSharedMemorySize, LDS_BYTES) != hipSuccess) { fprintf(stderr, "kernel_launch: hipFuncSetAttribute failed\n"); grid = -1; return; }
        if (hipOccupancyMaxActiveBlocksPerMultiprocessor(&per_cu, (const void*)mk_fwd, NTHR, LDS_BYTES) != hipSuccess || per_cu < 1) fprintf(stderr, "kernel_launch: note: occupancy query reports %d blocks per CU\n", per_cu);
        (void)hipGetLastError();
        grid = cus;
    }
    if (grid < 0) return;
    (void)in_sizes;
    if (hipMemsetAsync((char*)d_ws + WS_CTL, 0, CTL_ZERO_BYTES, stream) != hipSuccess) { fprintf(stderr, "kernel_launch: memset failed\n"); return; }
    Args a{};
    for (int i = 0; i < 24; ++i) a.in[i] = (const float*)d_in[i];
    a.out = (float*)d_out; a.ws = (unsigned char*)d_ws; a.pad = 0;
#if MK_SPLIT
    for (int p = 0; p < N_PHASES; ++p) { a.ph_lo = p; a.ph_hi = p + 1; a.li = p; hipLaunchKernelGGL(mk_fwd, dim3(grid), dim3(NTHR), LDS_BYTES, stream, a); }
#else
    a.ph_lo = 0; a.ph_hi = N_PHASES; a.li = 0;
    hipLaunchKernelGGL(mk_fwd, dim3(grid), dim3(NTHR), LDS_BYTES, stream, a);
#endif
    const hipError_t le = hipPeekAtLastError();
    if (le != hipSuccess) fprintf(stderr, "kernel_launch: launch failed: %s\n", hipGetErrorName(le));
}
```

Baseline: 3.295 ms.

## Split-K sample GEMM rows, move gate projection into LN, queue-driven sample work

The 256 sample rows of the out-projection and down-projection GEMMs now run in a separate split-K pass. Each K slice writes partials to a new float slab, and the following LayerNorm sums the slices together with the residual and gate. The input-gate and forget-gate columns are removed from the combined input-projection GEMM and computed per row inside the modulate and LN routines, using gate weights staged in LDS. Sample attention, sample mLSTM and attention-combine work move to a dynamic work queue, and a new sample-attention kernel is added. The aim is better CU balance for the small sample tail and less GEMM width, at the cost of extra slab traffic and more per-row dot-product work.

```diff
diff --git a/kernel.hip b/kernel.hip
--- a/kernel.hip
+++ b/kernel.hip
@@ -13,8 +13,8 @@
 __host__ __device__ __forceinline__ void stage_rc(int b, int& R, int& C) { const int st = b / 1024, sb = b % 1024, swz = sb ^ (((sb >> 9) & 1) << 5); R = (st >> 1) * 16 + swz / 64; C = (st & 1) * 32 + (swz % 64) / 2; }
 __host__ __device__ __forceinline__ int perm32(int rho) { const int n = rho >> 4, i = rho & 15; return 8 * (i >> 2) + 4 * n + (i & 3); }
 
-struct Unit { int pm, pn; };
-struct Gemm { const bf16_t* A; const bf16_t* Bt; int M, N, K; };
+struct Unit { int pm, pn, ks; };
+struct Gemm { const bf16_t* A; const bf16_t* Bt; int M, N, K, ld; };
 
 struct StaticOrder {
     int nM, nN, nwg, G, c;
@@ -23,7 +23,7 @@
         const long L = (long)i * G + c; if (L >= nwg) return false;
         int wgid = (int)L; { const int q = nwg / NXCD, r = nwg % NXCD, xcd = wgid % NXCD, off = wgid / NXCD; wgid = (xcd < r ? xcd * (q + 1) : r * (q + 1) + (xcd - r) * q) + off; }
         const int nig = WGM * nN, gid = wgid / nig, fm = gid * WGM, gsz = (nM - fm) < WGM ? (nM - fm) : WGM;
-        u.pm = fm + ((wgid % nig) % gsz); u.pn = (wgid % nig) / gsz; return true;
+        u.pm = fm + ((wgid % nig) % gsz); u.pn = (wgid % nig) / gsz; u.ks = 0; return true;
     }
     __device__ __forceinline__ void a_ready(const Unit&) const {}
     __device__ __forceinline__ void done(const Unit&) const {}
@@ -38,9 +38,9 @@
     unsigned voffA[2], voffB[2];
 #pragma unroll
     for (int i = 0; i < 2; ++i) { int R, C; stage_rc(tid * 16 + i * 8192, R, C); const int Rb = Epi::PERM ? ((R & ~31) + perm32(R & 31)) : R;
-        voffA[i] = (unsigned)(R * K + C) * 2u; voffB[i] = (unsigned)(Rb * K + C) * 2u; }
+        voffA[i] = (unsigned)(R * g.ld + C) * 2u; voffB[i] = (unsigned)(Rb * g.ld + C) * 2u; }
     const size_t kstep = (size_t)(BK * 2);
-    const size_t hstep = (size_t)HALF * K * 2;
+    const size_t hstep = (size_t)HALF * g.ld * 2;
     const size_t tstep = 2 * hstep;
     const unsigned ldsw = (unsigned)wid * 1024u;
     const int aoff = lds_byte(wr * 64 + fr, fq * 8), boff = lds_byte(wc * 32 + fr, fq * 8);
@@ -68,7 +68,7 @@
 #pragma unroll
                 for (int n = 0; n < 2; ++n) acc[a][b][m][n] = (f32x4){0.f, 0.f, 0.f, 0.f};
     bf16x8 At[4][2], B0[2][2], B1[2][2];
-    const char* cA = (const char*)g.A + (size_t)cur.pm * tstep; const char* cB = (const char*)g.Bt + (size_t)cur.pn * tstep;
+    const char* cA = (const char*)g.A + (size_t)cur.pm * tstep + (size_t)cur.ks * K * 2; const char* cB = (const char*)g.Bt + (size_t)cur.pn * tstep + (size_t)cur.ks * K * 2;
     S.a_ready(cur);
     if constexpr (SP2) {
         PG8_STAGE(PG8_SB(0, 0), cB, voffB); PG8_STAGE(PG8_SB(0, 1), cB + hstep, voffB); PG8_STAGE(PG8_SA(0, 0), cA, voffA); PG8_STAGE(PG8_SA(0, 1), cA + hstep, voffA);
@@ -85,7 +85,7 @@
     }
     for (;;) {
         const bool has_next = S.next(ui + 1, nxt);
-        const char* nA = has_next ? (const char*)g.A + (size_t)nxt.pm * tstep : cA; const char* nB = has_next ? (const char*)g.Bt + (size_t)nxt.pn * tstep : cB;
+        const char* nA = has_next ? (const char*)g.A + (size_t)nxt.pm * tstep + (size_t)nxt.ks * K * 2 : cA; const char* nB = has_next ? (const char*)g.Bt + (size_t)nxt.pn * tstep + (size_t)nxt.ks * K * 2 : cB;
         for (int t = 0; t < nt; t += 2) {
             const bool last = (t == nt - 2);
             const char* a1 = cA + (size_t)(t + 1) * kstep;
@@ -166,7 +166,7 @@
 #define LDS_WAIT() asm volatile("s_waitcnt lgkmcnt(0)" ::: "memory")
 #define VM_WAIT() asm volatile("s_waitcnt vmcnt(0)" ::: "memory")
 
-constexpr int DM = 2048, SEQ = 8192, NSMP = 256, MR = SEQ + NSMP, DFF = 5632, NUP = 2 * DFF, NINP = 6400, DIN = 6160, NMOD = 6 * DM, PW = 6144;
+constexpr int DM = 2048, SEQ = 8192, NSMP = 256, MR = SEQ + NSMP, DFF = 5632, NUP = 2 * DFF, NINP = 6144, DIN = 6160, NMOD = 6 * DM, PW = 6144;
 constexpr int NCH = 128, LCH = 64, NHM = 8, NUNIT = NCH * NHM;
 constexpr float ALPHA_RES = 1.4142135623730951f;
 constexpr float QSCALE = 0.12751743082459868f;
@@ -200,8 +200,10 @@
 constexpr size_t WS_XR   = WS_XA   + (size_t)MR * DM * 4;
 constexpr size_t WS_GV   = WS_XR   + (size_t)MR * DM * 4;
 constexpr size_t WS_ACT  = WS_GV   + (size_t)MR * NUP * 2;
-constexpr size_t WS_END  = WS_ACT  + (size_t)MR * DFF * 2;
+constexpr size_t WS_SLAB = WS_ACT  + (size_t)MR * DFF * 2;
+constexpr size_t WS_END  = WS_SLAB + (size_t)11 * NSMP * DM * 4;
 constexpr int CW_BAR = 4096;
+constexpr int CW_Q = 131072;
 
 constexpr int RING_BYTES = 131072, LDSCTL_OFF = RING_BYTES, MISC_OFF = LDSCTL_OFF + 320, LDS_BYTES = 147456;
 
@@ -224,6 +226,7 @@
 DI float frcp(float x) { return __builtin_amdgcn_rcpf(x); }
 DI float sigmoidf_(float x) { return frcp(1.f + fexp(-x)); }
 DI float siluf_(float x) { return x * sigmoidf_(x); }
+DI float logsigmoidf_(float v) { const float e = fexp(-fabsf(v)); return fminf(v, 0.f) - __logf(1.f + e); }
 DI int crow(int reg, int h) { return (reg & 3) + 8 * (reg >> 2) + 4 * h; }
 DI f32x16 zero16() { f32x16 z; for (int i = 0; i < 16; ++i) z[i] = 0.f; return z; }
 #define MFMA32(a, b, c) __builtin_amdgcn_mfma_f32_32x32x16_bf16((a), (b), (c), 0, 0, 0)
@@ -260,9 +263,7 @@
         const int bj = j0 / 128, h2 = (j0 % 128) / 64, ib = (j0 % 64) / 32;
         return 3088 + which * 1024 + (2 * tile + h2) * 128 + bj * 64 + 32 * ib;
     }
-    if (n0 < 6144) return 5136 + (n0 - 5120);
-    if (n0 == 6144) return 3072;
-    return 0;
+    return 5136 + (n0 - 5120);
 }
 DI void transpose_item(const float* W, int N, int K, bf16* WT, int drow0, int scol0, int k0, LAS float* scr, int lane) {
 #pragma unroll 8
@@ -275,13 +276,13 @@
         st16(WT + (size_t)(drow0 + n) * K + k0 + 8 * c, o); }
     LDS_WAIT();
 }
-constexpr int IT_IN = 32 * 200, IT_OUT = 32 * 64, IT_UP = 32 * 352, IT_DN = 88 * 64, IT_LAYER = IT_IN + IT_OUT + IT_UP + IT_DN;
+constexpr int IT_IN = 32 * 192, IT_OUT = 32 * 64, IT_UP = 32 * 352, IT_DN = 88 * 64, IT_LAYER = IT_IN + IT_OUT + IT_UP + IT_DN;
 
 DI void p0_weights(const float* w_in, const float* w_out, const float* w_up, const float* w_down, unsigned char* ws, LAS unsigned char* lds, int gw, int ngw, int wave, int lane) {
     LAS float* scr = (LAS float*)(lds + wave * 16384);
     for (int it = gw; it < 2 * IT_LAYER; it += ngw) {
         const int l = it / IT_LAYER; int r = it % IT_LAYER;
-        if (r < IT_IN) { const int kb = r / 200, nb = r % 200;
+        if (r < IT_IN) { const int kb = r / 192, nb = r % 192;
             transpose_item(w_in + (size_t)l * DM * DIN, DIN, DM, (bf16*)(ws + WS_WIN) + (size_t)l * NINP * DM, nb * 32, win_src_col(nb), kb * 64, scr, lane); continue; }
         r -= IT_IN;
         if (r < IT_OUT) { const int kb = r / 64, nb = r % 64;
@@ -342,22 +343,61 @@
         __syncthreads();
     }
 }
-DI void modulate_row(const float* xrow, const float* sh, const float* sc, bf16* urow, int lane) {
+DI void load_gate_w(const float* w_in_l, LAS float* Wg, int tid) {
+    for (int i = tid; i < DM * 16; i += NTHR) { const int k = i >> 4, c = i & 15; Wg[c * DM + k] = ldf(w_in_l + (size_t)k * DIN + 3072 + c); }
+}
+DI void gate_row(const f32x4 (&v)[8], const LAS float* Wg, const float* bgate, float* IG, float* LF, int row, int lane) {
+    float p[16];
+#pragma unroll
+    for (int c = 0; c < 16; ++c) { float a = 0.f;
+#pragma unroll
+        for (int j = 0; j < 8; ++j) { const f32x4 w = *(const LAS f32x4*)(Wg + c * DM + 256 * j + 4 * lane); a += v[j].x * w.x + v[j].y * w.y + v[j].z * w.z + v[j].w * w.w; }
+        p[c] = a; asm volatile("" ::: "memory"); }
+    float q[8], r[4], t2[2], t1;
+    { const bool hi = (lane & 32) != 0;
+#pragma unroll
+      for (int i = 0; i < 8; ++i) { const float keep = hi ? p[8 + i] : p[i], send = hi ? p[i] : p[8 + i]; q[i] = keep + __shfl_xor(send, 32); } }
+    { const bool hi = (lane & 16) != 0;
+#pragma unroll
+      for (int i = 0; i < 4; ++i) { const float keep = hi ? q[4 + i] : q[i], send = hi ? q[i] : q[4 + i]; r[i] = keep + __shfl_xor(send, 16); } }
+    { const bool hi = (lane & 8) != 0;
+#pragma unroll
+      for (int i = 0; i < 2; ++i) { const float keep = hi ? r[2 + i] : r[i], send = hi ? r[i] : r[2 + i]; t2[i] = keep + __shfl_xor(send, 8); } }
+    { const bool hi = (lane & 4) != 0; const float keep = hi ? t2[1] : t2[0], send = hi ? t2[0] : t2[1]; t1 = keep + __shfl_xor(send, 4); }
+    t1 += __shfl_xor(t1, 2); t1 += __shfl_xor(t1, 1);
+    if ((lane & 3) == 0) { const int c = (lane >> 2) & 15;
+        const float x = t1 + ldf(bgate + c);
+        if (c < 8) stf(IG + (size_t)row * 8 + c, x); else stf(LF + (size_t)row * 8 + (c - 8), logsigmoidf_(x)); }
+}
+DI void modulate_row(const float* xrow, const float* sh, const float* sc, bf16* urow, const LAS float* Wg, const float* bgate, float* IG, float* LF, int row, int lane) {
+    f32x4 u[8];
 #pragma unroll
     for (int j = 0; j < 8; ++j) { const int col = 4 * lane + 256 * j; const f32x4 v = ld4(xrow + col), a = ld4(sc + col), b = ld4(sh + col);
-        u32x2 o; o.x = pk2(v.x * (1.f + a.x) + b.x, v.y * (1.f + a.y) + b.y); o.y = pk2(v.z * (1.f + a.z) + b.z, v.w * (1.f + a.w) + b.w); st8(urow + col, o); }
-}
-DI void ln_row(const float* yrow, const float* g, const float* b, float* xo, const float* sh, const float* sc, bf16* urow, int lane) {
+        u[j] = v * (a + 1.f) + b; u32x2 o; o.x = pk2(u[j].x, u[j].y); o.y = pk2(u[j].z, u[j].w); st8(urow + col, o); }
+    gate_row(u, Wg, bgate, IG, LF, row, lane);
+}
+DI void ln_row(const float* yrow, const float* slab, int nslab, const float* res, const float* gate, const float* g, const float* b, float* xo, const float* sh, const float* sc, bf16* urow,
+               const LAS float* Wg, bool gates, const float* bgate, float* IG, float* LF, int row, int lane) {
     f32x4 v[8]; float s = 0.f;
-#pragma unroll
-    for (int j = 0; j < 8; ++j) { v[j] = ld4(yrow + 4 * lane + 256 * j); s += (v[j].x + v[j].y) + (v[j].z + v[j].w); }
+    if (yrow) {
+#pragma unroll
+        for (int j = 0; j < 8; ++j) v[j] = ld4(yrow + 4 * lane + 256 * j);
+    } else {
+#pragma unroll
+        for (int j = 0; j < 8; ++j) { const int col = 4 * lane + 256 * j; f32x4 a = ld4(slab + col);
+            for (int q = 1; q < nslab; ++q) a += ld4(slab + (size_t)q * NSMP * DM + col);
+            v[j] = ld4(res + col) * ALPHA_RES + (ld4(gate + col) + 1.f) * a; }
+    }
+#pragma unroll
+    for (int j = 0; j < 8; ++j) s += (v[j].x + v[j].y) + (v[j].z + v[j].w);
     const float mean = wave_sum(s) * (1.f / DM); float s2 = 0.f;
 #pragma unroll
     for (int j = 0; j < 8; ++j) { v[j] = v[j] - mean; s2 += (v[j].x * v[j].x + v[j].y * v[j].y) + (v[j].z * v[j].z + v[j].w * v[j].w); }
     const float rstd = 1.f / sqrtf(wave_sum(s2) * (1.f / DM) + 1e-5f);
 #pragma unroll
     for (int j = 0; j < 8; ++j) { const int col = 4 * lane + 256 * j; const f32x4 gg = ld4(g + col), bb = ld4(b + col); const f32x4 o = v[j] * rstd * gg + bb; st4(xo + col, o);
-        if (urow) { const f32x4 a = ld4(sc + col), c = ld4(sh + col); u32x2 w; w.x = pk2(o.x * (1.f + a.x) + c.x, o.y * (1.f + a.y) + c.y); w.y = pk2(o.z * (1.f + a.z) + c.z, o.w * (1.f + a.w) + c.w); st8(urow + col, w); } }
+        if (urow) { const f32x4 a = ld4(sc + col), c = ld4(sh + col); v[j] = o * (a + 1.f) + c; u32x2 w; w.x = pk2(v[j].x, v[j].y); w.y = pk2(v[j].z, v[j].w); st8(urow + col, w); } }
+    if (gates) gate_row(v, Wg, bgate, IG, LF, row, lane);
 }
 #define XB_TMO      128
 #define XB_XCNT(j)  (256  + 64 * (j))
@@ -428,16 +468,15 @@
 }
 
 DI u32x4 pack8(f32x4 a, f32x4 b) { u32x4 w; w.x = pg8::cvt_pk_bf16(a[0], a[1]); w.y = pg8::cvt_pk_bf16(a[2], a[3]); w.z = pg8::cvt_pk_bf16(b[0], b[1]); w.w = pg8::cvt_pk_bf16(b[2], b[3]); return w; }
-DI float logsigmoidf_(float v) { const float e = fexp(-fabsf(v)); return fminf(v, 0.f) - __logf(1.f + e); }
 
 struct EpiIn {
     static constexpr bool PERM = true, AFTER_DRAIN = false;
-    unsigned char* wsb; float* outb; const float* bgate; int l;
+    unsigned char* wsb; float* outb; int l;
     DI void operator()(const f32x4 (&acc)[2][2][4][2], const pg8::Unit& u, int wr, int wc, int fr, int fq) const {
-        bf16* P = (bf16*)(wsb + WS_P); float* IG = (float*)(wsb + WS_IG); float* LF = (float*)(wsb + WS_LF); const float* cosT = (const float*)(wsb + WS_ROPE); const float* sinT = cosT + 8200 * 64;
+        bf16* P = (bf16*)(wsb + WS_P); const float* cosT = (const float*)(wsb + WS_ROPE); const float* sinT = cosT + 8200 * 64;
         float* kp = outb + O_KP + (size_t)l * 2048 * 1024; float* vp = outb + O_VP + (size_t)l * 2048 * 1024; float* ks = outb + O_KS + (size_t)l * NSMP * 1024; float* vs = outb + O_VS + (size_t)l * NSMP * 1024;
         const int pn = u.pn, rowb = u.pm * 256 + wr * 64 + fr;
-        if (pn < 12 || (pn >= 20 && pn < 24)) {
+        if (pn < 12 || pn >= 20) {
             const float sc = (pn == 2 || pn == 3) ? 0.125f : 1.f;
             const int colP = (pn < 12 ? pn * 256 : 5120 + (pn - 20) * 256) + wc * 32 + 8 * fq;
 #pragma unroll
@@ -449,7 +488,7 @@
 #pragma unroll
                     for (int bj = 0; bj < 2; ++bj) { st16(rp + bj * 128, pack8(acc[ai][bj][m][0] * sc, acc[ai][bj][m][1] * sc));
                         if (o) { float* oc = o + (pn - 20) * 256 + bj * 128 + wc * 32 + 8 * fq; st4(oc, acc[ai][bj][m][0]); st4(oc + 4, acc[ai][bj][m][1]); } } }
-        } else if (pn < 20) {
+        } else {
             const bool isq = pn < 16; const int tile = (pn - 12) & 3, head = 2 * tile + (wc >> 1), i0 = 32 * (wc & 1) + 8 * fq;
             const float qs = isq ? QSCALE : 1.f;
             const int colP = (isq ? 3072 : 4096) + head * 128 + i0;
@@ -464,31 +503,30 @@
                     if (!isq) { float* o = nullptr; if (row >= SEQ) o = ks + (size_t)(row - SEQ) * 1024; else if (row >= SEQ - 2048) o = kp + (size_t)(row - (SEQ - 2048)) * 1024;
                         if (o) { o += head * 128 + i0; st4(o, o1a); st4(o + 4, o1b); st4(o + 64, o2a); st4(o + 68, o2b); } }
                     asm volatile("" ::: "memory"); }
-        } else {
-            if (wc == 0 && fq < 2) {
-#pragma unroll
-                for (int ai = 0; ai < 2; ++ai)
-#pragma unroll
-                    for (int m = 0; m < 4; ++m) { const int row = rowb + ai * 128 + m * 16;
-#pragma unroll
-                        for (int n = 0; n < 2; ++n)
-#pragma unroll
-                            for (int e = 0; e < 4; ++e) { const int hd = 4 * n + e; const float v = acc[ai][0][m][n][e] + ldf(bgate + fq * 8 + hd);
-                                if (fq == 0) stf(IG + (size_t)row * 8 + hd, v); else stf(LF + (size_t)row * 8 + hd, logsigmoidf_(v)); } }
-            }
         }
     }
 };
 struct EpiRes {
     static constexpr bool PERM = false, AFTER_DRAIN = false;
-    float* Y; const float* resP; const float* resS; const float* gate;
+    float* Y; const float* resP; const float* gate; float* slab;
     DI void operator()(const f32x4 (&acc)[2][2][4][2], const pg8::Unit& u, int wr, int wc, int fr, int fq) const {
         const int rowb = u.pm * 256 + wr * 64 + fr, col0 = u.pn * 256 + wc * 32 + 4 * fq;
+        if (u.pm >= 32) {
+#pragma unroll
+            for (int ai = 0; ai < 2; ++ai)
+#pragma unroll
+                for (int m = 0; m < 4; ++m) { float* sp = slab + ((size_t)u.ks * NSMP + (wr * 64 + fr + ai * 128 + m * 16)) * DM + col0;
+#pragma unroll
+                    for (int bj = 0; bj < 2; ++bj)
+#pragma unroll
+                        for (int n = 0; n < 2; ++n) st4(sp + bj * 128 + n * 16, acc[ai][bj][m][n]); }
+            return;
+        }
 #pragma unroll
         for (int ai = 0; ai < 2; ++ai)
 #pragma unroll
             for (int m = 0; m < 4; ++m) { const int row = rowb + ai * 128 + m * 16;
-                const float* res = row < SEQ ? resP + (size_t)row * DM : resS + (size_t)(row - SEQ) * DM; const float* gp = gate + (size_t)mod_row(row) * NMOD; float* yp = Y + (size_t)row * DM;
+                const float* res = resP + (size_t)row * DM; const float* gp = gate; float* yp = Y + (size_t)row * DM;
 #pragma unroll
                 for (int bj = 0; bj < 2; ++bj)
 #pragma unroll
@@ -810,7 +848,96 @@
     __syncthreads();
 }
 
-DI void sample_attn_unit(const bf16* P, const float* ck, const float* cv, bf16* CAT, int b, int head, LAS unsigned char* lds, int wave, int lane) {
+DI int sa_slot_idx(int tile, int s) {
+    if (tile < 24) { const int sl = tile * 32 + s; return (sl >> 3) * 16 + (sl & 7); }
+    if (tile < 40) return 1536 + (tile - 24) * 32 + s;
+    return s < 8 ? 2048 + s : -1;
+}
+DI void sample_attn_unit(const bf16* P, const float* ck, const float* cv, bf16* CAT, int b, int head, LAS unsigned char* lds, unsigned ldsbase, int tid, int wave, int lane0) {
+    const int lane = lane0, r31 = lane & 31, h = lane >> 5, R0 = SEQ + 8 * b;
+    LAS unsigned char* vtp = lds + wave * (32 * VPITCH); const unsigned vt = ldsbase + (unsigned)wave * (32 * VPITCH);
+    LAS float* Ow = (LAS float*)(lds + 73728);
+    LAS float* Mw = (LAS float*)(lds + 73728 + 32768);
+    LAS float* Lw = Mw + 64;
+    bf16x8 Qf[8];
+    { const bf16* qp = P + (size_t)(R0 + (r31 & 7)) * PW + 3072 + head * 128 + 8 * h;
+#pragma unroll
+      for (int ks = 0; ks < 8; ++ks) { u32x4 q = ld16(qp + 16 * ks); if (r31 >= 8) q = (u32x4){0u, 0u, 0u, 0u}; Qf[ks] = __builtin_bit_cast(bf16x8, q); } }
+    f32x16 O[4];
+#pragma unroll
+    for (int d = 0; d < 4; ++d) O[d] = zero16();
+    float mrun = -1e30f, lrun = 0.f;
+    const float* ckb = ck + (size_t)b * 2048 * 1024 + head * 128; const float* cvb = cv + (size_t)b * 2048 * 1024 + head * 128;
+    for (int tile = wave; tile < 41; tile += 8) {
+        int lq = lane; asm volatile("" : "+v"(lq));
+        const int r31 = lq & 31, h = lq >> 5, lane = lq;
+        f32x16 S = zero16();
+        if (tile < 40) {
+            const float* kp = ckb + (size_t)sa_slot_idx(tile, r31) * 1024 + 8 * h;
+#pragma unroll
+            for (int ks = 0; ks < 8; ++ks) { const f32x4 a = ld4(kp + 16 * ks), c = ld4(kp + 16 * ks + 4);
+                u32x4 w; w.x = pk2(a.x, a.y); w.y = pk2(a.z, a.w); w.z = pk2(c.x, c.y); w.w = pk2(c.z, c.w); S = MFMA32(__builtin_bit_cast(bf16x8, w), Qf[ks], S);
+                if (ks == 3) asm volatile("" ::: "memory"); }
+            asm volatile("" ::: "memory");
+#pragma unroll
+            for (int i = 0; i < 16; ++i) { const int id = i * 64 + lane, row = id >> 5, c4 = id & 31; const f32x4 v = ld4(cvb + (size_t)sa_slot_idx(tile, row) * 1024 + 4 * c4);
+                u32x2 w; w.x = pk2(v.x, v.y); w.y = pk2(v.z, v.w); *(LAS u32x2*)(vtp + row * VPITCH + c4 * 8) = w;
+                if ((i & 7) == 7) asm volatile("" ::: "memory"); }
+        } else {
+            const bf16* kp = P + (size_t)(R0 + (r31 & 7)) * PW + 4096 + head * 128 + 8 * h;
+#pragma unroll
+            for (int ks = 0; ks < 8; ++ks) { u32x4 w = ld16(kp + 16 * ks); if (r31 >= 8) w = (u32x4){0u, 0u, 0u, 0u}; S = MFMA32(__builtin_bit_cast(bf16x8, w), Qf[ks], S); }
+#pragma unroll
+            for (int i = 0; i < 8; ++i) { const int id = i * 64 + lane, row = id >> 4, ch = id & 15; u32x4 w = ld16(P + (size_t)(R0 + (row & 7)) * PW + 5120 + head * 128 + ch * 8); if (row >= 8) w = (u32x4){0u, 0u, 0u, 0u};
+                *(LAS u32x4*)(vtp + row * VPITCH + ch * 16) = w; }
+        }
+        float tmax = -INFINITY;
+#pragma unroll
+        for (int reg = 0; reg < 16; ++reg) { const int idx = sa_slot_idx(tile, crow(reg, h)); const int dist = 2048 + r31 - idx;
+            int mult = 0;
+            if (idx >= 0 && r31 < 8 && dist >= 0) mult = (dist <= 128 ? 1 : 0) + (((dist & 3) == 0 && dist <= 512) ? 1 : 0) + (((dist & 15) == 0 && dist <= 2048) ? 1 : 0);
+            if (mult) tmax = fmaxf(tmax, S[reg]);
+            const float lm = mult == 3 ? 1.5849625f : (mult == 2 ? 1.f : 0.f);
+            S[reg] = mult ? S[reg] + lm : -INFINITY; }
+        tmax = fmaxf(tmax, __shfl_xor(tmax, 32));
+        const float mnew = fmaxf(mrun, tmax), alpha = fexp2(mrun - mnew); mrun = mnew;
+        float psum = 0.f;
+#pragma unroll
+        for (int reg = 0; reg < 16; ++reg) { S[reg] = fexp2(S[reg] - mnew); psum += S[reg]; }
+        psum += __shfl_xor(psum, 32);
+        lrun = lrun * alpha + psum;
+#pragma unroll
+        for (int d = 0; d < 4; ++d) O[d] = O[d] * alpha;
+        const bf16x8 P0 = pack_step(S, 0), P1 = pack_step(S, 1);
+        LDS_WAIT();
+#pragma unroll
+        for (int d = 0; d < 4; ++d) {
+            const bf16x8 A0 = tr_pair(vt, VPITCH, 4 * h, 8 + 4 * h, 32 * d, lane);
+            O[d] = MFMA32(A0, P0, O[d]);
+            const bf16x8 A1 = tr_pair(vt, VPITCH, 16 + 4 * h, 24 + 4 * h, 32 * d, lane);
+            O[d] = MFMA32(A1, P1, O[d]);
+        }
+    }
+    if (r31 < 8) {
+#pragma unroll
+        for (int d = 0; d < 4; ++d)
+#pragma unroll
+            for (int reg = 0; reg < 16; ++reg) Ow[(wave * 8 + r31) * 128 + 32 * d + crow(reg, h)] = O[d][reg];
+        if (h == 0) { Mw[wave * 8 + r31] = mrun; Lw[wave * 8 + r31] = lrun; }
+    }
+    __syncthreads();
+#pragma unroll
+    for (int i = 0; i < 2; ++i) { const int e = tid + 512 * i, t = e >> 7, d = e & 127; float M = -1e30f;
+#pragma unroll
+        for (int w = 0; w < 8; ++w) M = fmaxf(M, Mw[w * 8 + t]);
+        float num = 0.f, den = 0.f;
+#pragma unroll
+        for (int w = 0; w < 8; ++w) { const float f = fexp2(Mw[w * 8 + t] - M); num += f * Ow[(w * 8 + t) * 128 + d]; den += f * Lw[w * 8 + t]; }
+        *(GAS unsigned short*)(CAT + (size_t)(R0 + t) * DM + 1024 + head * 128 + d) = (unsigned short)f2bf(num / den); }
+    __syncthreads();
+}
+
+DI void sample_attn_unit_v1(const bf16* P, const float* ck, const float* cv, bf16* CAT, int b, int head, LAS unsigned char* lds, int wave, int lane) {
     LAS float* sc = (LAS float*)lds + wave * 136;
     const int t = wave, half = lane >> 5, r31 = lane & 31, R0 = SEQ + 8 * b;
     f32x4 q;
@@ -882,6 +1009,26 @@
 struct Args { const float* in[24]; float* out; unsigned char* ws; int ph_lo, ph_hi, li, pad; };
 
 typedef const Args __attribute__((address_space(4)))* KArgs;
+struct GOrder {
+    pg8::StaticOrder so; int mode, nS, nUnits, G, c; pg8::Unit one;
+    DI bool next(int i, pg8::Unit& u) const {
+        if (mode == 0) return so.next(i, u);
+        if (mode == 1) { const int L = i * G + c; if (L >= nUnits) return false; u.pm = 32; u.pn = L / nS; u.ks = L % nS; return true; }
+        if (i) return false; u = one; return true;
+    }
+    DI void a_ready(const pg8::Unit&) const {}
+    DI void done(const pg8::Unit&) const {}
+};
+DI GOrder order_static(int M, int N, int G, int c) { GOrder o; o.so.init(M, N, G, c); o.mode = 0; o.nS = 1; o.nUnits = 0; o.G = G; o.c = c; o.one = pg8::Unit{0, 0, 0}; return o; }
+DI GOrder order_split(int nN, int nS, int G, int c) { GOrder o; o.so.init(256, 256, G, c); o.mode = 1; o.nS = nS; o.nUnits = nN * nS; o.G = G; o.c = c; o.one = pg8::Unit{0, 0, 0}; return o; }
+DI GOrder order_one(int pm, int pn) { GOrder o; o.so.init(256, 256, 1, 0); o.mode = 2; o.nS = 1; o.nUnits = 1; o.G = 1; o.c = 0; o.one = pg8::Unit{pm, pn, 0}; return o; }
+DI int dequeue(gu32* qw, volatile LAS unsigned* slot, int tid) {
+    __syncthreads();
+    if (tid == 0) *slot = __hip_atomic_fetch_add(qw, 1u, RLX_AGENT);
+    __syncthreads();
+    return (int)*slot;
+}
+
 __global__ void __launch_bounds__(NTHR, 2) mk_fwd(Args a) {
     extern __shared__ __attribute__((aligned(16))) unsigned char lds_raw[];
     LAS unsigned char* lds = (LAS unsigned char*)lds_raw;
@@ -898,86 +1045,113 @@
 #ifndef MK_MASK
 #define MK_MASK 0xFFFFFFFFu
 #endif
-#ifndef MK_P0
-#define MK_P0 7
+#ifndef MK_DBL
+#define MK_DBL 0u
 #endif
-#ifndef MK_P3
-#define MK_P3 15
+#ifndef MK_C
+#define MK_C 15
 #endif
 #define RUN(k) (lo <= (k) && (k) < hi)
 #define EN(j) ((MK_MASK >> (j)) & 1u)
+#define REPS(j) (((MK_DBL >> (j)) & 1u) ? 2 : 1)
 #define SEAM(k) do { if (RUN(k) && RUN((k) + 1)) xcd_barrier(bar); } while (0)
 #define PH() int ln = lane, td = tid; unsigned char* wsl = ws; float* out = out0; KArgs ka = ka0; asm volatile("" : "+v"(ln), "+v"(td), "+s"(wsl), "+s"(out), "+s"(ka)); \
              const int gw = bid * NWAVES + wave, ngw = G * NWAVES, gt = bid * NTHR + td, ngt = G * NTHR; (void)ln; (void)td; (void)gw; (void)ngw; (void)gt; (void)ngt; (void)out; (void)ka
 #define W_(T, off) ((T*)(wsl + (off)))
 #define IN_(k) (ka->in[k])
-
-    if (EN(0) && RUN(0)) {
-        if (MK_P0 & 1) { PH(); p0_mod(IN_(8), IN_(9), IN_(10), IN_(11), W_(float, WS_MOD), lds, bid, G, td, wave, ln); }
-        if (MK_P0 & 2) { PH(); p0_rope(W_(float, WS_ROPE), W_(float, WS_ROPE) + 8200 * 64, gt, ngt); }
-        if (MK_P0 & 4) { PH(); p0_weights(IN_(12), IN_(15), IN_(18), IN_(21), wsl, lds, gw, ngw, wave, ln); }
+#define QW_(q) ((gu32*)wsl + CW_Q + 64 * (q))
+#define PHQ() ln = lane; td = tid; wsl = ws; out = out0; ka = ka0; asm volatile("" : "+v"(ln), "+v"(td), "+s"(wsl), "+s"(out), "+s"(ka))
+
+    if (EN(0) && RUN(0)) for (int rep_ = 0; rep_ < REPS(0); ++rep_) {
+        { PH(); p0_mod(IN_(8), IN_(9), IN_(10), IN_(11), W_(float, WS_MOD), lds, bid, G, td, wave, ln); }
+        { PH(); p0_rope(W_(float, WS_ROPE), W_(float, WS_ROPE) + 8200 * 64, gt, ngt); }
+        { PH(); p0_weights(IN_(12), IN_(15), IN_(18), IN_(21), wsl, lds, gw, ngw, wave, ln); }
+        __syncthreads();
     }
     SEAM(0);
-    if (EN(1) && RUN(1)) { PH(); const float* xp = IN_(0); const float* xs = IN_(1);
+    if (EN(1) && RUN(1)) for (int rep_ = 0; rep_ < REPS(1); ++rep_) { PH(); const float* xp = IN_(0); const float* xs = IN_(1);
+        load_gate_w(IN_(12), (LAS float*)lds, td); __syncthreads();
         for (int row = gw; row < MR; row += ngw) { const float* x = row < SEQ ? xp + (size_t)row * DM : xs + (size_t)(row - SEQ) * DM; const float* mr = W_(float, WS_MOD) + (size_t)mod_row(row) * NMOD;
-            modulate_row(x, mr, mr + DM, W_(bf16, WS_U) + (size_t)row * DM, ln); }
+            modulate_row(x, mr, mr + DM, W_(bf16, WS_U) + (size_t)row * DM, (const LAS float*)lds, IN_(13), W_(float, WS_IG), W_(float, WS_LF), row, ln); }
+        __syncthreads();
     }
     SEAM(1);
     for (int l = 0; l < 2; ++l) {
         const int pb = 2 + 10 * l;
-        if (EN(2) && RUN(pb + 0)) { PH();
-            pg8::Gemm g{W_(bf16, WS_U), W_(bf16, WS_WIN) + (size_t)l * NINP * DM, MR, NINP, DM}; pg8::StaticOrder S; S.init(MR, NINP, G, bid);
-            EpiIn E{wsl, out, IN_(13) + l * 16, l};
-            pg8::gemm_phase<EpiIn, pg8::StaticOrder, true, true>(lds, g, S, E);
+        if (EN(2) && RUN(pb + 0)) for (int rep_ = 0; rep_ < REPS(2); ++rep_) { PH();
+            pg8::Gemm g{W_(bf16, WS_U), W_(bf16, WS_WIN) + (size_t)l * NINP * DM, SEQ, NINP, DM, DM}; const GOrder S = order_static(SEQ, NINP, G, bid);
+            EpiIn E{wsl, out, l};
+            pg8::gemm_phase<EpiIn, GOrder, true, true>(lds, g, S, E);
         }
         SEAM(pb + 0);
-        if (EN(3) && RUN(pb + 1)) {
-            if (MK_P3 & 1) { PH(); for (int u = bid; u < 768; u += G) attn_prompt_unit(W_(bf16, WS_P), W_(bf16, WS_OPART), W_(float, WS_ML), u, lds, ldsbase, wave, ln); }
+        if (EN(3) && RUN(pb + 1)) for (int rep_ = 0; rep_ < REPS(3); ++rep_) { PH();
+            for (;;) { const int it = dequeue(QW_(4 * l + 2 * rep_), MISC + 16, td); PHQ();
+                if (it < 24) { pg8::Gemm g{W_(bf16, WS_U), W_(bf16, WS_WIN) + (size_t)l * NINP * DM, MR, NINP, DM, DM}; const GOrder S = order_one(32, it); EpiIn E{wsl, out, l};
+                    pg8::gemm_phase<EpiIn, GOrder, true, true>(lds, g, S, E); }
+                else if (it < 24 + 768) attn_prompt_unit(W_(bf16, WS_P), W_(bf16, WS_OPART), W_(float, WS_ML), it - 24, lds, ldsbase, wave, ln);
+                else if (it < 24 + 768 + NUNIT / 2) mlstm_m1_item(W_(bf16, WS_P), W_(float, WS_IG), W_(float, WS_LF), W_(float, WS_SCAL), W_(float, WS_DCT), it - (24 + 768), lds, ldsbase, wave, ln);
+                else break; }
             __syncthreads();
-            if (MK_P3 & 2) { PH(); for (int it = bid; it < NUNIT / 2; it += G) mlstm_m1_item(W_(bf16, WS_P), W_(float, WS_IG), W_(float, WS_LF), W_(float, WS_SCAL), W_(float, WS_DCT), it, lds, ldsbase, wave, ln); }
-            if (MK_P3 & 4) { PH(); for (int u = bid; u < 256; u += G) { const int b = u >> 3, hd = u & 7; const size_t so = ((size_t)(l * 32 + b) * 8 + hd);
-                sample_mlstm_unit(W_(bf16, WS_P), W_(float, WS_IG), W_(float, WS_LF), IN_(4) + so * 8192, IN_(5) + so * 64, IN_(6) + so, IN_(14) + l * 1024, W_(bf16, WS_CAT), out + O_CS + so * 8192, out + O_NS + so * 64, out + O_MS + so, b, hd, lds, td, wave, ln); } }
-            if (MK_P3 & 8) { PH(); for (int u = bid; u < 256; u += G) { const int b = u >> 3, hd = u & 7;
-                sample_attn_unit(W_(bf16, WS_P), IN_(2) + (size_t)l * 32 * 2048 * 1024, IN_(3) + (size_t)l * 32 * 2048 * 1024, W_(bf16, WS_CAT), b, hd, lds, wave, ln); } }
+        }
+        SEAM(pb + 1);
+        if (EN(4) && RUN(pb + 2)) for (int rep_ = 0; rep_ < REPS(4); ++rep_) { PH();
+            for (;;) { const int it = dequeue(QW_(4 * l + 2 * rep_ + 1), MISC + 16, td); PHQ();
+                if (it < 129) { if (MK_C & 1) mlstm_m2(W_(float, WS_SCAL), W_(float, WS_DCT), W_(bf16, WS_CST), W_(float, WS_MST), out + O_CP + (size_t)l * 65536, out + O_NP + (size_t)l * 512, out + O_MP + (size_t)l * 8, it * NTHR + td); }
+                else if (it < 129 + 256) { const int u = it - 129, b = u >> 3, hd = u & 7;
+#ifdef MK_SA_V1
+                    sample_attn_unit_v1(W_(bf16, WS_P), IN_(2) + (size_t)l * 32 * 2048 * 1024, IN_(3) + (size_t)l * 32 * 2048 * 1024, W_(bf16, WS_CAT), b, hd, lds, wave, ln); }
+#else
+                    if (MK_C & 2) sample_attn_unit(W_(bf16, WS_P), IN_(2) + (size_t)l * 32 * 2048 * 1024, IN_(3) + (size_t)l * 32 * 2048 * 1024, W_(bf16, WS_CAT), b, hd, lds, ldsbase, td, wave, ln); }
+#endif
+                else if (it < 129 + 512) { const int u = it - (129 + 256), b = u >> 3, hd = u & 7; const size_t so = ((size_t)(l * 32 + b) * 8 + hd);
+                    if (MK_C & 4) sample_mlstm_unit(W_(bf16, WS_P), W_(float, WS_IG), W_(float, WS_LF), IN_(4) + so * 8192, IN_(5) + so * 64, IN_(6) + so, IN_(14) + l * 1024, W_(bf16, WS_CAT), out + O_CS + so * 8192, out + O_NS + so * 64, out + O_MS + so, b, hd, lds, td, wave, ln); }
+                else if (it < 129 + 512 + 256) { const int ch = it - (129 + 512); if (MK_C & 8) for (int e = ch * 4096 + td; e < (ch + 1) * 4096; e += NTHR) attn_combine(W_(bf16, WS_OPART), W_(float, WS_ML), W_(bf16, WS_CAT), e); }
+                else break; }
             __syncthreads();
         }
-        SEAM(pb + 1);
-        if (EN(4) && RUN(pb + 2)) { PH();
-            if (gt < 8 * 8256) mlstm_m2(W_(float, WS_SCAL), W_(float, WS_DCT), W_(bf16, WS_CST), W_(float, WS_MST), out + O_CP + (size_t)l * 65536, out + O_NP + (size_t)l * 512, out + O_MP + (size_t)l * 8, gt);
-            else if (ngt > 8 * 8256) { for (int e = gt - 8 * 8256; e < SEQ * 128; e += ngt - 8 * 8256) attn_combine(W_(bf16, WS_OPART), W_(float, WS_ML), W_(bf16, WS_CAT), e); }
-        }
         SEAM(pb + 2);
-        if (EN(5) && RUN(pb + 3)) { PH(); for (int it = bid; it < NUNIT / 4; it += G) mlstm_m3_item(W_(bf16, WS_P), W_(float, WS_SCAL), W_(bf16, WS_CST), W_(float, WS_MST), IN_(14) + l * 1024, W_(bf16, WS_CAT), it, lds, ldsbase, wave, ln); }
+        if (EN(5) && RUN(pb + 3)) for (int rep_ = 0; rep_ < REPS(5); ++rep_) { PH(); for (int it = bid; it < NUNIT / 4; it += G) mlstm_m3_item(W_(bf16, WS_P), W_(float, WS_SCAL), W_(bf16, WS_CST), W_(float, WS_MST), IN_(14) + l * 1024, W_(bf16, WS_CAT), it, lds, ldsbase, wave, ln); }
         SEAM(pb + 3);
-        if (EN(6) && RUN(pb + 4)) { PH();
-            pg8::Gemm g{W_(bf16, WS_CAT), W_(bf16, WS_WOUT) + (size_t)l * DM * DM, MR, DM, DM}; pg8::StaticOrder S; S.init(MR, DM, G, bid);
-            EpiRes E{W_(float, WS_Y), l == 0 ? IN_(0) : W_(float, WS_XR), l == 0 ? IN_(1) : W_(float, WS_XR) + (size_t)SEQ * DM, W_(float, WS_MOD) + (size_t)l * 33 * NMOD + 2 * DM};
-            pg8::gemm_phase<EpiRes, pg8::StaticOrder, true, true>(lds, g, S, E);
+        if (EN(6) && RUN(pb + 4)) for (int rep_ = 0; rep_ < REPS(6); ++rep_) { PH();
+            EpiRes E{W_(float, WS_Y), l == 0 ? IN_(0) : W_(float, WS_XR), W_(float, WS_MOD) + (size_t)l * 33 * NMOD + 2 * DM, W_(float, WS_SLAB)};
+#pragma nounroll
+            for (int pass = 0; pass < 2; ++pass) {
+                pg8::Gemm g{W_(bf16, WS_CAT), W_(bf16, WS_WOUT) + (size_t)l * DM * DM, MR, DM, pass ? 512 : DM, DM};
+                const GOrder S = pass ? order_split(8, 4, G, bid) : order_static(SEQ, DM, G, bid);
+                pg8::gemm_phase<EpiRes, GOrder, true, true>(lds, g, S, E); }
         }
         SEAM(pb + 4);
-        if (EN(7) && RUN(pb + 5)) { PH(); const float* lg = IN_(16) + l * DM; const float* lb = IN_(17) + l * DM;
-            for (int row = gw; row < MR; row += ngw) { const float* mr = W_(float, WS_MOD) + ((size_t)l * 33 + mod_row(row)) * NMOD;
-                ln_row(W_(float, WS_Y) + (size_t)row * DM, lg, lb, W_(float, WS_XA) + (size_t)row * DM, mr + 3 * DM, mr + 4 * DM, W_(bf16, WS_U) + (size_t)row * DM, ln); }
+        if (EN(7) && RUN(pb + 5)) for (int rep_ = 0; rep_ < REPS(7); ++rep_) { PH(); const float* lg = IN_(16) + l * DM; const float* lb = IN_(17) + l * DM; const float* xs = l == 0 ? IN_(1) : W_(float, WS_XR) + (size_t)SEQ * DM;
+            for (int row = gw; row < MR; row += ngw) { const float* mr = W_(float, WS_MOD) + ((size_t)l * 33 + mod_row(row)) * NMOD; const bool smp = row >= SEQ;
+                ln_row(smp ? (const float*)nullptr : W_(float, WS_Y) + (size_t)row * DM, W_(float, WS_SLAB) + (size_t)(row - SEQ) * DM, 4, xs + (size_t)(row - SEQ) * DM, mr + 2 * DM,
+                       lg, lb, W_(float, WS_XA) + (size_t)row * DM, mr + 3 * DM, mr + 4 * DM, W_(bf16, WS_U) + (size_t)row * DM, (const LAS float*)lds, false, nullptr, nullptr, nullptr, row, ln); }
         }
         SEAM(pb + 5);
-        if (EN(8) && RUN(pb + 6)) { PH();
-            pg8::Gemm g{W_(bf16, WS_U), W_(bf16, WS_WUP) + (size_t)l * NUP * DM, MR, NUP, DM}; pg8::StaticOrder S; S.init(MR, NUP, G, bid);
+        if (EN(8) && RUN(pb + 6)) for (int rep_ = 0; rep_ < REPS(8); ++rep_) { PH();
+            pg8::Gemm g{W_(bf16, WS_U), W_(bf16, WS_WUP) + (size_t)l * NUP * DM, MR, NUP, DM, DM}; const GOrder S = order_static(MR, NUP, G, bid);
             EpiUp E{W_(bf16, WS_GV), out + O_BP + (size_t)l * 2 * DFF, out + O_BS + (size_t)l * 32 * 2 * DFF};
-            pg8::gemm_phase<EpiUp, pg8::StaticOrder, true, true>(lds, g, S, E);
+            pg8::gemm_phase<EpiUp, GOrder, true, true>(lds, g, S, E);
         }
         SEAM(pb + 6);
-        if (EN(9) && RUN(pb + 7)) { PH(); const float* cw = IN_(19) + (size_t)l * 3 * DFF; const float* cb = IN_(20) + (size_t)l * DFF; const float* sc = IN_(7) + (size_t)l * 32 * 2 * DFF;
+        if (EN(9) && RUN(pb + 7)) for (int rep_ = 0; rep_ < REPS(9); ++rep_) { PH(); const float* cw = IN_(19) + (size_t)l * 3 * DFF; const float* cb = IN_(20) + (size_t)l * DFF; const float* sc = IN_(7) + (size_t)l * 32 * 2 * DFF;
             for (int e = gt; e < (256 + 32) * 704; e += ngt) conv_task(W_(bf16, WS_GV), W_(bf16, WS_ACT), cw, cb, sc, e); }
         SEAM(pb + 7);
-        if (EN(10) && RUN(pb + 8)) { PH();
-            pg8::Gemm g{W_(bf16, WS_ACT), W_(bf16, WS_WDN) + (size_t)l * DM * DFF, MR, DM, DFF}; pg8::StaticOrder S; S.init(MR, DM, G, bid);
-            EpiRes E{W_(float, WS_Y), W_(float, WS_XA), W_(float, WS_XA) + (size_t)SEQ * DM, W_(float, WS_MOD) + (size_t)l * 33 * NMOD + 5 * DM};
-            pg8::gemm_phase<EpiRes, pg8::StaticOrder, true, true>(lds, g, S, E);
+        if (EN(10) && RUN(pb + 8)) for (int rep_ = 0; rep_ < REPS(10); ++rep_) { PH();
+            EpiRes E{W_(float, WS_Y), W_(float, WS_XA), W_(float, WS_MOD) + (size_t)l * 33 * NMOD + 5 * DM, W_(float, WS_SLAB)};
+#pragma nounroll
+            for (int pass = 0; pass < 2; ++pass) {
+                pg8::Gemm g{W_(bf16, WS_ACT), W_(bf16, WS_WDN) + (size_t)l * DM * DFF, MR, DM, pass ? 512 : DFF, DFF};
+                const GOrder S = pass ? order_split(8, 11, G, bid) : order_static(SEQ, DM, G, bid);
+                pg8::gemm_phase<EpiRes, GOrder, true, true>(lds, g, S, E); }
         }
         SEAM(pb + 8);
-        if (EN(11) && RUN(pb + 9)) { PH(); const float* lg = IN_(22) + l * DM; const float* lb = IN_(23) + l * DM; float* xo = l == 0 ? W_(float, WS_XR) : out + O_XP;
+        if (EN(11) && RUN(pb + 9)) for (int rep_ = 0; rep_ < REPS(11); ++rep_) { PH(); const float* lg = IN_(22) + l * DM; const float* lb = IN_(23) + l * DM; float* xo = l == 0 ? W_(float, WS_XR) : out + O_XP;
+            if (l == 0) { load_gate_w(IN_(12) + (size_t)DM * DIN, (LAS float*)lds, td); __syncthreads(); }
             for (int row = gw; row < MR; row += ngw) { const float* mr = W_(float, WS_MOD) + (size_t)(33 + mod_row(row)) * NMOD;
-                ln_row(W_(float, WS_Y) + (size_t)row * DM, lg, lb, xo + (size_t)row * DM, mr, mr + DM, l == 0 ? W_(bf16, WS_U) + (size_t)row * DM : (bf16*)nullptr, ln); }
+                const float* mr0 = W_(float, WS_MOD) + ((size_t)l * 33 + mod_row(row)) * NMOD; const bool smp = row >= SEQ;
+                ln_row(smp ? (const float*)nullptr : W_(float, WS_Y) + (size_t)row * DM, W_(float, WS_SLAB) + (size_t)(row - SEQ) * DM, 11, W_(float, WS_XA) + (size_t)row * DM, mr0 + 5 * DM,
+                       lg, lb, xo + (size_t)row * DM, mr, mr + DM, l == 0 ? W_(bf16, WS_U) + (size_t)row * DM : (bf16*)nullptr, (const LAS float*)lds, l == 0, IN_(13) + 16, W_(float, WS_IG), W_(float, WS_LF), row, ln); }
+            __syncthreads();
         }
         SEAM(pb + 9);
     }
```

Result: faster. 2.958 ms (-10.2%).
